# Kernel optimization log

Measured on AMD Instinct MI355X. Metric: run time of the kernel, lower is better.

## Reference

```python
"""Two-layer hybrid backbone for a diffusion / flow-matching generator over latent tokens.

The residual stream holds latent tokens x (BATCH, SEQ, D_MODEL) and context tokens ctx (BATCH, CTX_LEN, D_MODEL).
Both pass through the SAME layer weights. Latent tokens are modulated adaLN-style by SiLU(c) (c: (BATCH, D_MODEL));
context tokens by SiLU(c_ctx) (c_ctx: (D_MODEL,)) through the same per-layer linear map.
Even layers: one combined input projection feeding (A) multi-head latent attention (low-rank q / kv compression,
decoupled rotary key with 2-D axial rotary over the latent grid, QK-norm) and (B) a short gated depthwise
width-3 convolution; head-group outputs are concatenated into one output projection.
Odd layers: (C) Fourier token mixing: per channel group, real part of the orthonormal 2-D DFT over
(positions, group channels), followed by a linear map.
Every layer is followed by a dense SwiGLU FFN. Latent queries attend in one softmax to all latent keys plus all
context keys; context queries attend to context keys only; convolution and Fourier treat the two sequences separately.
Output: latent stream (BATCH, SEQ, D_MODEL).
"""
import jax, jax.numpy as jnp
from jax import lax

D_MODEL = 1024
BATCH = 2
SEQ = 8192
DEPTH = 2

GRID_W = 64
CTX_LEN = 256
N_EVEN = (DEPTH + 1) // 2
N_ODD = DEPTH // 2

MLA_HEADS = 8
QK_NOPE_DIM = 64
QK_ROPE_DIM = 32
QK_HEAD_DIM = QK_NOPE_DIM + QK_ROPE_DIM
V_HEAD_DIM = 64
Q_LORA_RANK = 384
KV_LORA_RANK = 256
QK_SCALE = QK_HEAD_DIM ** -0.5
ROPE_BASE = 10000.0
BLOCK_Q = 128
CONV_GROUPS = 8
CONV_GROUP_DIM = 64
CONV_DIM = CONV_GROUPS * CONV_GROUP_DIM
CONV_WIDTH = 3
CONV_OFFSET = Q_LORA_RANK + KV_LORA_RANK + QK_ROPE_DIM
IN_PROJ_DIM = CONV_OFFSET + 3 * CONV_DIM
MIX_OUT_DIM = MLA_HEADS * V_HEAD_DIM + CONV_DIM
FOURIER_GROUPS = 4
FOURIER_GROUP_DIM = D_MODEL // FOURIER_GROUPS
D_FF = ((8 * D_MODEL + 3 * 256 - 1) // (3 * 256)) * 256
EPS = 1e-6


def rmsnorm(x, g):
    xf = x.astype(jnp.float32)
    y = xf * lax.rsqrt(jnp.mean(xf * xf, axis=-1, keepdims=True) + EPS)
    return (y * g.astype(jnp.float32)).astype(x.dtype)


def axial_angles(T):
    rows = T // GRID_W
    row = jnp.broadcast_to(jnp.arange(rows)[:, None], (rows, GRID_W)).reshape(-1).astype(jnp.float32)
    col = jnp.broadcast_to(jnp.arange(GRID_W)[None, :], (rows, GRID_W)).reshape(-1).astype(jnp.float32)
    half = QK_ROPE_DIM // 2
    inv = 1.0 / (ROPE_BASE ** (jnp.arange(0, half, 2, dtype=jnp.float32) / half))
    return row[:, None] * inv, col[:, None] * inv


def rotate(x, ang):
    cos = jnp.cos(ang)[:, None, :].astype(x.dtype)
    sin = jnp.sin(ang)[:, None, :].astype(x.dtype)
    x1, x2 = jnp.split(x, 2, axis=-1)
    return jnp.concatenate([x1 * cos - x2 * sin, x2 * cos + x1 * sin], axis=-1)


def axial_rope(x, ang_row, ang_col):
    half = QK_ROPE_DIM // 2
    return jnp.concatenate([rotate(x[..., :half], ang_row), rotate(x[..., half:], ang_col)], axis=-1)


def mla_qkv(proj, q_norm_g, kv_norm_g, w_uq, w_ukv, q_gain, k_gain, angles):
    B, T, _ = proj.shape
    cq = proj[..., :Q_LORA_RANK]
    ckv = proj[..., Q_LORA_RANK:Q_LORA_RANK + KV_LORA_RANK]
    k_pe = proj[..., Q_LORA_RANK + KV_LORA_RANK:CONV_OFFSET]
    q = (rmsnorm(cq, q_norm_g) @ w_uq).reshape(B, T, MLA_HEADS, QK_HEAD_DIM)
    kv = (rmsnorm(ckv, kv_norm_g) @ w_ukv).reshape(B, T, MLA_HEADS, QK_NOPE_DIM + V_HEAD_DIM)
    k_nope, v = kv[..., :QK_NOPE_DIM], kv[..., QK_NOPE_DIM:]
    k = jnp.concatenate([k_nope, jnp.broadcast_to(k_pe[:, :, None, :], (B, T, MLA_HEADS, QK_ROPE_DIM))], axis=-1)
    q = rmsnorm(q, q_gain)
    k = rmsnorm(k, k_gain)
    if angles is not None:
        ang_row, ang_col = angles
        q = jnp.concatenate([q[..., :QK_NOPE_DIM], axial_rope(q[..., QK_NOPE_DIM:], ang_row, ang_col)], axis=-1)
        k = jnp.concatenate([k[..., :QK_NOPE_DIM], axial_rope(k[..., QK_NOPE_DIM:], ang_row, ang_col)], axis=-1)
    return q, k, v


def attend(q, k, v):
    s = jnp.einsum('bqhd,bkhd->bhqk', q, k, preferred_element_type=jnp.float32) * QK_SCALE
    p = jax.nn.softmax(s, axis=-1)
    return jnp.einsum('bhqk,bkhd->bqhd', p.astype(v.dtype), v)


def attend_blocked(q, k, v):
    B, S, H, D = q.shape
    nb = S // BLOCK_Q
    qb = q.reshape(B, nb, BLOCK_Q, H, D).transpose(1, 0, 2, 3, 4)
    ob = lax.map(lambda qi: attend(qi, k, v), qb)
    return ob.transpose(1, 0, 2, 3, 4).reshape(B, S, H * V_HEAD_DIM)


def short_conv(p, conv_w):
    b_gate, c_gate, u = jnp.split(p, 3, axis=-1)
    z = c_gate * u
    T = z.shape[1]
    zp = jnp.pad(z, ((0, 0), (1, 1), (0, 0)))
    y = zp[:, 0:T] * conv_w[0] + zp[:, 1:T + 1] * conv_w[1] + zp[:, 2:T + 2] * conv_w[2]
    return b_gate * y


def even_mixer(h_lat, h_ctx, w_in, q_norm_g, kv_norm_g, w_uq, w_ukv, q_gain, k_gain, conv_w, w_o, with_ctx_out):
    B, S, _ = h_lat.shape
    L = h_ctx.shape[1]
    p_lat = h_lat @ w_in
    p_ctx = h_ctx @ w_in
    q_l, k_l, v_l = mla_qkv(p_lat, q_norm_g, kv_norm_g, w_uq, w_ukv, q_gain, k_gain, axial_angles(S))
    q_c, k_c, v_c = mla_qkv(p_ctx, q_norm_g, kv_norm_g, w_uq, w_ukv, q_gain, k_gain, None)
    k_all = jnp.concatenate([k_l, k_c], axis=1)
    v_all = jnp.concatenate([v_l, v_c], axis=1)
    a_l = attend_blocked(q_l, k_all, v_all)
    s_l = short_conv(p_lat[..., CONV_OFFSET:], conv_w)
    out_l = jnp.concatenate([a_l, s_l], axis=-1) @ w_o
    if not with_ctx_out:
        return out_l, None
    a_c = attend(q_c, k_c, v_c).reshape(B, L, MLA_HEADS * V_HEAD_DIM)
    s_c = short_conv(p_ctx[..., CONV_OFFSET:], conv_w)
    out_c = jnp.concatenate([a_c, s_c], axis=-1) @ w_o
    return out_l, out_c


def fourier_mixer(h, w_f):
    B, T, _ = h.shape
    hg = h.astype(jnp.float32).reshape(B, T, FOURIER_GROUPS, FOURIER_GROUP_DIM)
    f = jnp.fft.fft2(hg, axes=(1, 3), norm="ortho").real
    return f.reshape(B, T, D_MODEL).astype(h.dtype) @ w_f


def swiglu(h, w1, w3, w2):
    return (jax.nn.silu(h @ w1) * (h @ w3)) @ w2


def ada(cvec, w, b):
    return jnp.split(jax.nn.silu(cvec) @ w + b, 6, axis=-1)


def setup_inputs(seed: int = 0) -> dict:
    key = jax.random.key(seed)
    ks = jax.random.split(key, 24)
    nrm = jax.random.normal
    f32 = jnp.float32
    D = D_MODEL
    return {
        "x": nrm(ks[0], (BATCH, SEQ, D), f32),
        "c": nrm(ks[1], (BATCH, D), f32),
        "ctx": nrm(ks[2], (BATCH, CTX_LEN, D), f32),
        "c_ctx": nrm(ks[3], (D,), f32),
        "ada_w": nrm(ks[4], (DEPTH, D, 6 * D), f32) * D ** -0.5,
        "ada_b": nrm(ks[5], (DEPTH, 6 * D), f32) * 0.01,
        "norm1_g": 1.0 + 0.02 * nrm(ks[6], (DEPTH, D), f32),
        "norm2_g": 1.0 + 0.02 * nrm(ks[7], (DEPTH, D), f32),
        "w_in": nrm(ks[8], (N_EVEN, D, IN_PROJ_DIM), f32) * D ** -0.5,
        "q_norm_g": 1.0 + 0.02 * nrm(ks[9], (N_EVEN, Q_LORA_RANK), f32),
        "kv_norm_g": 1.0 + 0.02 * nrm(ks[10], (N_EVEN, KV_LORA_RANK), f32),
        "w_uq": nrm(ks[11], (N_EVEN, Q_LORA_RANK, MLA_HEADS * QK_HEAD_DIM), f32) * Q_LORA_RANK ** -0.5,
        "w_ukv": nrm(ks[12], (N_EVEN, KV_LORA_RANK, MLA_HEADS * (QK_NOPE_DIM + V_HEAD_DIM)), f32) * KV_LORA_RANK ** -0.5,
        "q_gain": 1.0 + 0.02 * nrm(ks[13], (N_EVEN, QK_HEAD_DIM), f32),
        "k_gain": 1.0 + 0.02 * nrm(ks[14], (N_EVEN, QK_HEAD_DIM), f32),
        "conv_w": nrm(ks[15], (N_EVEN, CONV_WIDTH, CONV_DIM), f32) * CONV_WIDTH ** -0.5,
        "w_o": nrm(ks[16], (N_EVEN, MIX_OUT_DIM, D), f32) * MIX_OUT_DIM ** -0.5,
        "w_fourier": nrm(ks[17], (N_ODD, D, D), f32) * D ** -0.5,
        "ffn_w1": nrm(ks[18], (DEPTH, D, D_FF), f32) * D ** -0.5,
        "ffn_w3": nrm(ks[19], (DEPTH, D, D_FF), f32) * D ** -0.5,
        "ffn_w2": nrm(ks[20], (DEPTH, D_FF, D), f32) * D_FF ** -0.5,
    }


def reference(x, c, ctx, c_ctx, ada_w, ada_b, norm1_g, norm2_g, w_in, q_norm_g, kv_norm_g, w_uq, w_ukv,
              q_gain, k_gain, conv_w, w_o, w_fourier, ffn_w1, ffn_w3, ffn_w2):
    for i in range(DEPTH):
        last = i == DEPTH - 1
        j = i // 2
        sh1, sc1, g1, sh2, sc2, g2 = [m[:, None, :] for m in ada(c, ada_w[i], ada_b[i])]
        csh1, csc1, cg1, csh2, csc2, cg2 = ada(c_ctx, ada_w[i], ada_b[i])
        h_l = rmsnorm(x, norm1_g[i]) * (1 + sc1) + sh1
        if i % 2 == 0:
            h_c = rmsnorm(ctx, norm1_g[i]) * (1 + csc1) + csh1
            out_l, out_c = even_mixer(h_l, h_c, w_in[j], q_norm_g[j], kv_norm_g[j], w_uq[j], w_ukv[j],
                                      q_gain[j], k_gain[j], conv_w[j], w_o[j], not last)
        else:
            out_l = fourier_mixer(h_l, w_fourier[j])
            out_c = None
            if not last:
                h_c = rmsnorm(ctx, norm1_g[i]) * (1 + csc1) + csh1
                out_c = fourier_mixer(h_c, w_fourier[j])
        x = x + g1 * out_l
        x = x + g2 * swiglu(rmsnorm(x, norm2_g[i]) * (1 + sc2) + sh2, ffn_w1[i], ffn_w3[i], ffn_w2[i])
        if not last:
            ctx = ctx + cg1 * out_c
            ctx = ctx + cg2 * swiglu(rmsnorm(ctx, norm2_g[i]) * (1 + csc2) + csh2, ffn_w1[i], ffn_w3[i], ffn_w2[i])
    return x
```

## Files before the change

kernel.hip:

```cpp
#include <hip/hip_runtime.h>
#include <hip/hip_cooperative_groups.h>
#include <cstdio>
#include <cstdint>
namespace cg = cooperative_groups;
#ifndef PROBE_SYNC
#define PROBE_SYNC 1
#endif
#ifndef PROBE_ATTN
#define PROBE_ATTN 1
#endif
#ifndef PROBE_FFNUP
#define PROBE_FFNUP 1
#endif

#define LAS __attribute__((address_space(3)))
typedef unsigned short bf16_t;
typedef short bf16x8 __attribute__((ext_vector_type(8)));
typedef short s16x4 __attribute__((ext_vector_type(4)));
typedef float f32x4 __attribute__((ext_vector_type(4)));
typedef float f32x16 __attribute__((ext_vector_type(16)));
typedef unsigned u32x4 __attribute__((ext_vector_type(4)));
typedef unsigned u32x2 __attribute__((ext_vector_type(2)));
typedef float f32x2 __attribute__((ext_vector_type(2)));

constexpr int DM = 1024, SEQ = 8192, ML = 16384, MC = 512, MT = ML + MC;
constexpr int NINP = 2304, NIN = 2208, QR = 384, KVR = 256, NH = 8, DQK = 96, DFF = 2816, NKEY = 8448;
constexpr float EPS = 1e-6f;
constexpr float QSC = 0.10206207261596575f * 1.4426950408889634f;

constexpr size_t MiB = 1u << 20;
constexpr size_t WS_MOD = 1 * MiB;
constexpr size_t WS_WIN = 2 * MiB;
constexpr size_t WS_WUQ = WS_WIN + (size_t)NINP * 1024 * 2;
constexpr size_t WS_WUKV = WS_WUQ + (size_t)768 * 384 * 2;
constexpr size_t WS_WO = WS_WUKV + (size_t)1024 * 256 * 2;
constexpr size_t WS_WF = WS_WO + 2 * MiB;
constexpr size_t WS_WC = WS_WF + 2 * MiB;
constexpr size_t WS_D256 = WS_WC + 4 * MiB;
constexpr size_t WS_W1D = WS_D256 + 262144;
constexpr size_t WS_W2D = WS_W1D + 131072;
constexpr size_t WS_W13 = WS_W2D + 65536;
constexpr size_t W13_BYTES = (size_t)2 * DFF * 1024 * 2;
constexpr size_t WS_W2 = WS_W13 + 2 * W13_BYTES;
constexpr size_t W2_BYTES = (size_t)1024 * DFF * 2;
constexpr size_t WS_WEND = WS_W2 + 2 * W2_BYTES;
static_assert(WS_WEND <= 56 * MiB, "weights");
constexpr size_t WS_A = 56 * MiB;
constexpr size_t WS_B = 89 * MiB;
constexpr size_t WS_Q = WS_B;
constexpr size_t WS_KV = WS_B + 24 * MiB;
constexpr size_t WS_C = 164 * MiB;
constexpr size_t WS_CQN = WS_C;
constexpr size_t WS_CKVN = WS_C + 12 * MiB + 512 * 1024;
constexpr size_t WS_KF = WS_C;
constexpr size_t WS_VT = WS_C + 25 * MiB;
constexpr size_t WS_KPE = 206 * MiB;
constexpr size_t WS_H = WS_B;
constexpr size_t WS_Z1 = WS_B;
constexpr size_t WS_G2 = WS_B + 64 * MiB;
constexpr size_t WS_XB = 218 * MiB;
constexpr size_t WS_END = 256 * MiB;

__device__ __forceinline__ unsigned f2bf(float f) { unsigned u = __builtin_bit_cast(unsigned, f); return (u + 0x7fffu + ((u >> 16) & 1u)) >> 16; }
__device__ __forceinline__ unsigned pk2(float lo, float hi) { return f2bf(lo) | (f2bf(hi) << 16); }
__device__ __forceinline__ float bflo(unsigned w) { return __builtin_bit_cast(float, w << 16); }
__device__ __forceinline__ float bfhi(unsigned w) { return __builtin_bit_cast(float, w & 0xffff0000u); }
__device__ __forceinline__ float bf1(bf16_t h) { return __builtin_bit_cast(float, (unsigned)h << 16); }
__device__ __forceinline__ unsigned cvt_pk_bf16(float lo, float hi) { unsigned r; asm volatile("v_cvt_pk_bf16_f32 %0, %1, %2" : "=v"(r) : "v"(lo), "v"(hi)); return r; }
__device__ __forceinline__ float wave_sum(float v) {
#pragma unroll
    for (int o = 1; o < 64; o <<= 1) v += __shfl_xor(v, o);
    return v;
}
__device__ __forceinline__ float sin_rev(float r) { return __builtin_amdgcn_sinf(r); }
__device__ __forceinline__ float cos_rev(float r) { return __builtin_amdgcn_cosf(r); }
__device__ __forceinline__ float silu_f(float x) { return x * __builtin_amdgcn_rcpf(1.0f + __builtin_amdgcn_exp2f(-1.4426950408889634f * x)); }
#define LDS_WAIT() asm volatile("s_waitcnt lgkmcnt(0)" ::: "memory")

namespace pg8 {
constexpr int BM = 256, BK = 64, HALF = 128, HTB = HALF * BK * 2, STAGE_BYTES = 8 * HTB, NXCD = 8, WGM = 8;
__host__ __device__ __forceinline__ int lds_byte(int r, int c) { const int st = (r >> 4) * 2 + (c >> 5), rr = r & 15, cc = c & 31, ob = rr * 64 + cc * 2; return st * 1024 + (ob ^ (((ob >> 9) & 1) << 5)); }
__host__ __device__ __forceinline__ void stage_rc(int b, int& R, int& C) { const int st = b / 1024, sb = b % 1024, swz = sb ^ (((sb >> 9) & 1) << 5); R = (st >> 1) * 16 + swz / 64; C = (st & 1) * 32 + (swz % 64) / 2; }
__host__ __device__ __forceinline__ int perm32(int rho) { const int n = rho >> 4, i = rho & 15; return 8 * (i >> 2) + 4 * n + (i & 3); }

__device__ __forceinline__ void glds16s(const char* sbase, unsigned voff, unsigned lds_dst) { unsigned keep;
    asm volatile("s_mov_b32 %0, m0\n\ts_mov_b32 m0, %3\n\ts_nop 0\n\tglobal_load_lds_dwordx4 %1, %2\n\ts_mov_b32 m0, %0" : "=&s"(keep) : "v"(voff), "s"(sbase), "s"(lds_dst) : "memory"); }
struct Unit { int pm, pn; };
struct StaticOrder {
    int nM, nN, nwg, G, c;
    __device__ void init(int M, int N, int G_, int c_) { nM = M / BM; nN = N / BM; nwg = nM * nN; G = G_; c = c_; }
    __device__ bool next(int i, Unit& u) const {
        const long L = (long)i * G + c; if (L >= nwg) return false;
        int wgid = (int)L; { const int q = nwg / NXCD, r = nwg % NXCD, xcd = wgid % NXCD, off = wgid / NXCD; wgid = (xcd < r ? xcd * (q + 1) : r * (q + 1) + (xcd - r) * q) + off; }
        const int nig = WGM * nN, gid = wgid / nig, fm = gid * WGM, gsz = (nM - fm) < WGM ? (nM - fm) : WGM;
        u.pm = fm + ((wgid % nig) % gsz); u.pn = (wgid % nig) / gsz; return true;
    }
};
struct ProbStd {
    const char* A; const char* B; int K; unsigned rsA, rsB; size_t hsA, hsB, tsA, tsB;
    __device__ __forceinline__ const char* a_base(const Unit& u) const { return A + (size_t)u.pm * tsA; }
    __device__ __forceinline__ const char* b_base(const Unit& u) const { return B + (size_t)u.pn * tsB; }
};
__device__ __forceinline__ ProbStd make_std(const void* A, int lda, const void* B, int ldb, int K) {
    ProbStd p; p.A = (const char*)A; p.B = (const char*)B; p.K = K; p.rsA = lda * 2; p.rsB = ldb * 2;
    p.hsA = (size_t)128 * lda * 2; p.hsB = (size_t)128 * ldb * 2; p.tsA = 2 * p.hsA; p.tsB = 2 * p.hsB; return p;
}

template <class Epi, class Prob, bool ALIGN_EPI>
__device__ __forceinline__ void gemm_phase(LAS unsigned char* lds, const Prob& P, const StaticOrder& S, const Epi& E) {
    int tid = threadIdx.x; asm volatile("" : "+v"(tid));
    const int wid = __builtin_amdgcn_readfirstlane(tid >> 6), lane = tid & 63, wr = wid >> 2, wc = wid & 3, fr = lane & 15, fq = lane >> 4;
    const int nt = P.K / BK;
    unsigned voffA[2], voffB[2];
#pragma unroll
    for (int i = 0; i < 2; ++i) { int R, C; stage_rc(tid * 16 + i * 8192, R, C); const int Rb = (R & ~31) + perm32(R & 31);
        voffA[i] = (unsigned)R * P.rsA + (unsigned)C * 2u; voffB[i] = (unsigned)Rb * P.rsB + (unsigned)C * 2u; }
    const size_t kstep = (size_t)(BK * 2);
    const size_t hstepA = P.hsA, hstepB = P.hsB;
    const unsigned ldsw = (unsigned)wid * 1024u;
    const unsigned lds0 = (unsigned)(size_t)lds;
    const int aoff = lds_byte(wr * 64 + fr, fq * 8), boff = lds_byte(wc * 32 + fr, fq * 8);
#define PG8_SA(b, h) (((b) * 2 + (h)) * HTB)
#define PG8_SB(b, h) ((4 + (b) * 2 + (h)) * HTB)
#define PG8_STAGE(bufoff, gbase, voff) do { _Pragma("unroll") for (int _i = 0; _i < 2; ++_i) \
        glds16s((gbase), (voff)[_i], lds0 + (unsigned)(bufoff) + ldsw + _i * 8192u); } while (0)
#define PG8_LDA(dst, b, h) do { _Pragma("unroll") for (int m = 0; m < 4; ++m) _Pragma("unroll") for (int k = 0; k < 2; ++k) dst[m][k] = *(const LAS bf16x8*)(lds + PG8_SA(b, h) + aoff + m * 2048 + k * 1024); } while (0)
#define PG8_LDB(dst, b, h) do { _Pragma("unroll") for (int n = 0; n < 2; ++n) _Pragma("unroll") for (int k = 0; k < 2; ++k) dst[n][k] = *(const LAS bf16x8*)(lds + PG8_SB(b, h) + boff + n * 2048 + k * 1024); } while (0)
#define PG8_MMA(ai, bj, At, Bt) do { __builtin_amdgcn_s_setprio(1); _Pragma("unroll") for (int m = 0; m < 4; ++m) _Pragma("unroll") for (int n = 0; n < 2; ++n) _Pragma("unroll") for (int k = 0; k < 2; ++k) \
        acc[ai][bj][m][n] = __builtin_amdgcn_mfma_f32_16x16x32_bf16(Bt[n][k], At[m][k], acc[ai][bj][m][n], 0, 0, 0); __builtin_amdgcn_s_setprio(0); } while (0)
#define PG8_WAIT_V(n) asm volatile("s_waitcnt vmcnt(" #n ")" ::: "memory")
#define PG8_WAIT_L(n) asm volatile("s_waitcnt lgkmcnt(" #n ")" ::: "memory")
#define PG8_BAR __builtin_amdgcn_s_barrier()
#define PG8_SCHED __builtin_amdgcn_sched_barrier(0)
    Unit cur, nxt; int ui = 0;
    if (!S.next(0, cur)) return;
    f32x4 acc[2][2][4][2];
#pragma unroll
    for (int a = 0; a < 2; ++a)
#pragma unroll
        for (int b = 0; b < 2; ++b)
#pragma unroll
            for (int m = 0; m < 4; ++m)
#pragma unroll
                for (int n = 0; n < 2; ++n) acc[a][b][m][n] = (f32x4){0.f, 0.f, 0.f, 0.f};
    bf16x8 At[4][2], B0[2][2], B1[2][2];
    const char* cA = P.a_base(cur); const char* cB = P.b_base(cur);
    PG8_STAGE(PG8_SB(0, 0), cB, voffB); PG8_STAGE(PG8_SB(0, 1), cB + hstepB, voffB); PG8_STAGE(PG8_SA(0, 0), cA, voffA); PG8_STAGE(PG8_SA(0, 1), cA + hstepA, voffA);
    if (wr == 1) PG8_BAR;
    PG8_WAIT_V(2); PG8_BAR;
    PG8_STAGE(PG8_SB(1, 0), cB + kstep, voffB); PG8_STAGE(PG8_SA(1, 0), cA + kstep, voffA); PG8_STAGE(PG8_SB(1, 1), cB + hstepB + kstep, voffB);
    PG8_WAIT_V(6); PG8_BAR;
    for (;;) {
        const bool has_next = S.next(ui + 1, nxt);
        const char* nA = has_next ? P.a_base(nxt) : cA; const char* nB = has_next ? P.b_base(nxt) : cB;
        for (int t = 0; t < nt; t += 2) {
            const bool last = (t == nt - 2);
            const char* a1 = cA + (size_t)(t + 1) * kstep;
            const char* a2 = last ? nA : cA + (size_t)(t + 2) * kstep; const char* b2 = last ? nB : cB + (size_t)(t + 2) * kstep;
            const char* a3 = a2 + kstep; const char* b3 = b2 + kstep;
            PG8_LDB(B0, 0, 0); PG8_LDB(B1, 0, 1); PG8_SCHED; PG8_LDA(At, 0, 0); PG8_STAGE(PG8_SA(1, 1), a1 + hstepA, voffA);
            PG8_WAIT_V(8); PG8_WAIT_L(0); PG8_BAR; PG8_MMA(0, 0, At, B0); PG8_MMA(0, 1, At, B1); PG8_BAR; PG8_SCHED;
            PG8_LDA(At, 0, 1); PG8_STAGE(PG8_SB(0, 0), b2, voffB); PG8_STAGE(PG8_SB(0, 1), b2 + hstepB, voffB); PG8_STAGE(PG8_SA(0, 0), a2, voffA);
            PG8_WAIT_V(8); PG8_WAIT_L(0); PG8_BAR; PG8_MMA(1, 0, At, B0); PG8_MMA(1, 1, At, B1); PG8_BAR; PG8_SCHED;
            PG8_LDB(B0, 1, 0); PG8_LDB(B1, 1, 1); PG8_SCHED; PG8_LDA(At, 1, 0); PG8_STAGE(PG8_SA(0, 1), a2 + hstepA, voffA);
            PG8_WAIT_V(8); PG8_WAIT_L(0); PG8_BAR; PG8_MMA(0, 0, At, B0); PG8_MMA(0, 1, At, B1); PG8_BAR; PG8_SCHED;
            PG8_LDA(At, 1, 1); PG8_STAGE(PG8_SB(1, 0), b3, voffB); PG8_STAGE(PG8_SB(1, 1), b3 + hstepB, voffB); PG8_STAGE(PG8_SA(1, 0), a3, voffA);
            PG8_WAIT_V(8); PG8_WAIT_L(0); PG8_BAR; PG8_MMA(1, 0, At, B0); PG8_MMA(1, 1, At, B1); PG8_BAR; PG8_SCHED;
        }
        if constexpr (ALIGN_EPI) { if (wr == 0) PG8_BAR; }
        { int fr_ = fr, fq_ = fq; asm volatile("" : "+v"(fr_), "+v"(fq_)); E(acc, cur, wr, wc, fr_, fq_); }
        if (!has_next) break;
#pragma unroll
        for (int a = 0; a < 2; ++a)
#pragma unroll
            for (int b = 0; b < 2; ++b)
#pragma unroll
                for (int m = 0; m < 4; ++m)
#pragma unroll
                    for (int n = 0; n < 2; ++n) acc[a][b][m][n] = (f32x4){0.f, 0.f, 0.f, 0.f};
        cur = nxt; cA = nA; cB = nB; ++ui;
        if constexpr (ALIGN_EPI) { if (wr == 1) PG8_BAR; }
    }
    PG8_WAIT_V(0);
    if constexpr (!ALIGN_EPI) { if (wr == 0) PG8_BAR; }
    PG8_BAR;
#undef PG8_SA
#undef PG8_SB
#undef PG8_STAGE
#undef PG8_LDA
#undef PG8_LDB
#undef PG8_MMA
#undef PG8_WAIT_V
#undef PG8_WAIT_L
#undef PG8_BAR
#undef PG8_SCHED
}

typedef f32x4 Acc[2][2][4][2];
struct EpiBf16 {
    bf16_t* O; int ldc;
    __device__ __forceinline__ void operator()(const Acc& acc, const Unit& u, int wr, int wc, int fr, int fq) const {
        const int row0 = u.pm * BM + wr * 64 + fr, col0 = u.pn * BM + wc * 32 + 8 * fq;
#pragma unroll
        for (int ai = 0; ai < 2; ++ai)
#pragma unroll
            for (int m = 0; m < 4; ++m) { bf16_t* rowp = O + (size_t)(row0 + ai * HALF + m * 16) * ldc + col0;
#pragma unroll
                for (int bj = 0; bj < 2; ++bj) { const f32x4 v0 = acc[ai][bj][m][0], v1 = acc[ai][bj][m][1];
                    u32x4 w; w.x = cvt_pk_bf16(v0[0], v0[1]); w.y = cvt_pk_bf16(v0[2], v0[3]); w.z = cvt_pk_bf16(v1[0], v1[1]); w.w = cvt_pk_bf16(v1[2], v1[3]);
                    *(u32x4*)(rowp + bj * HALF) = w; } }
    }
};
__device__ __forceinline__ void ld8(const float* p, f32x4& a, f32x4& b) { a = *(const f32x4*)p; b = *(const f32x4*)(p + 4); }
__device__ __forceinline__ void ld8(const bf16_t* p, f32x4& a, f32x4& b) { const u32x4 w = *(const u32x4*)p; a = (f32x4){bflo(w.x), bfhi(w.x), bflo(w.y), bfhi(w.y)}; b = (f32x4){bflo(w.z), bfhi(w.z), bflo(w.w), bfhi(w.w)}; }
__device__ __forceinline__ void st8(float* p, const f32x4& a, const f32x4& b) { *(f32x4*)p = a; *(f32x4*)(p + 4) = b; }
__device__ __forceinline__ void st8(bf16_t* p, const f32x4& a, const f32x4& b) { u32x4 w; w.x = cvt_pk_bf16(a[0], a[1]); w.y = cvt_pk_bf16(a[2], a[3]); w.z = cvt_pk_bf16(b[0], b[1]); w.w = cvt_pk_bf16(b[2], b[3]); *(u32x4*)p = w; }
template <class TR, class TO> struct EpiResid {
    const TR* res; TO* out; const float* gate0; int gstride;
    __device__ __forceinline__ void operator()(const Acc& acc, const Unit& u, int wr, int wc, int fr, int fq) const {
        const int row0 = u.pm * BM + wr * 64 + fr, col0 = u.pn * BM + wc * 32 + 8 * fq;
        const float* gp = gate0 + (size_t)(u.pm >> 5) * gstride + col0;
        f32x4 g[2][2];
#pragma unroll
        for (int bj = 0; bj < 2; ++bj)
#pragma unroll
            for (int n = 0; n < 2; ++n) g[bj][n] = *(const f32x4*)(gp + bj * HALF + 4 * n);
#pragma unroll
        for (int ai = 0; ai < 2; ++ai)
#pragma unroll
            for (int m = 0; m < 4; ++m) { const size_t off = (size_t)(row0 + ai * HALF + m * 16) * 1024 + col0;
#pragma unroll
                for (int bj = 0; bj < 2; ++bj) { f32x4 r0, r1; ld8(res + off + bj * HALF, r0, r1);
                    st8(out + off + bj * HALF, r0 + g[bj][0] * acc[ai][bj][m][0], r1 + g[bj][1] * acc[ai][bj][m][1]); } }
    }
};
struct EpiSwiglu {
    bf16_t* H;
    __device__ __forceinline__ void operator()(const Acc& acc, const Unit& u, int wr, int wc, int fr, int fq) const {
        const int row0 = u.pm * BM + wr * 64 + fr, col0 = u.pn * HALF + wc * 32 + 8 * fq;
#pragma unroll
        for (int ai = 0; ai < 2; ++ai)
#pragma unroll
            for (int m = 0; m < 4; ++m) { bf16_t* rowp = H + (size_t)(row0 + ai * HALF + m * 16) * DFF + col0;
                f32x4 h0, h1;
#pragma unroll
                for (int j = 0; j < 4; ++j) { h0[j] = silu_f(acc[ai][0][m][0][j]) * acc[ai][1][m][0][j]; h1[j] = silu_f(acc[ai][0][m][1][j]) * acc[ai][1][m][1][j]; }
                u32x4 w; w.x = cvt_pk_bf16(h0[0], h0[1]); w.y = cvt_pk_bf16(h0[2], h0[3]); w.z = cvt_pk_bf16(h1[0], h1[1]); w.w = cvt_pk_bf16(h1[2], h1[3]);
                *(u32x4*)rowp = w; }
    }
};
struct EpiG1 {
    bf16_t* Z1;
    __device__ __forceinline__ void operator()(const Acc& acc, const Unit& u, int wr, int wc, int fr, int fq) const {
        const unsigned b = u.pn >> 5, q = u.pn & 31, ns0 = wc * 32 + 8 * fq;
        const unsigned j0 = u.pm * BM + wr * 64 + fr;
        const unsigned cs = j0 >> 10;
        bf16_t* base = Z1 + ((size_t)(b * 1024u) * 64u * 256u + (size_t)(2u * q) * 256u + cs * 128u + ns0);
#pragma unroll
        for (int ai = 0; ai < 2; ++ai)
#pragma unroll
            for (int m = 0; m < 4; ++m) { const unsigned ch = (j0 + ai * HALF + m * 16) & 1023u; bf16_t* rp = base + (size_t)ch * (64u * 256u);
#pragma unroll
                for (int bj = 0; bj < 2; ++bj) { const f32x4 v0 = acc[ai][bj][m][0], v1 = acc[ai][bj][m][1];
                    u32x4 w; w.x = cvt_pk_bf16(v0[0], v0[1]); w.y = cvt_pk_bf16(v0[2], v0[3]); w.z = cvt_pk_bf16(v1[0], v1[1]); w.w = cvt_pk_bf16(v1[2], v1[3]);
                    *(u32x4*)(rp + bj * 256) = w; }
                asm volatile("" ::: "memory"); }
    }
};
struct EpiG2 {
    bf16_t* G2;
    __device__ __forceinline__ void operator()(const Acc& acc, const Unit& u, int wr, int wc, int fr, int fq) const {
        const unsigned rho00 = u.pn * BM + wc * 32 + 8 * fq;
#pragma unroll
        for (int m = 0; m < 4; ++m) { const unsigned ka = wr * 64 + m * 16 + fr; const float kaf = (float)ka * (1.0f / 8192.0f);
#pragma unroll
            for (int bj = 0; bj < 2; ++bj) { const unsigned rho0 = rho00 + bj * HALF, bc = rho0 >> 6, nf0 = rho0 & 63u;
                bf16_t* dp = G2 + ((size_t)(bc * 128u + ka) * 128u + nf0);
#pragma unroll
                for (int n = 0; n < 2; ++n) { const f32x4 gr = acc[0][bj][m][n], gi = acc[1][bj][m][n]; f32x4 o_r, o_i;
#pragma unroll
                    for (int j = 0; j < 4; ++j) { const float rev = (float)(nf0 + 4 * n + j) * kaf; const float c = cos_rev(rev), s = sin_rev(rev);
                        o_r[j] = gr[j] * c + gi[j] * s; o_i[j] = gi[j] * c - gr[j] * s; }
                    u32x2 wre, wim; wre.x = cvt_pk_bf16(o_r[0], o_r[1]); wre.y = cvt_pk_bf16(o_r[2], o_r[3]); wim.x = cvt_pk_bf16(o_i[0], o_i[1]); wim.y = cvt_pk_bf16(o_i[2], o_i[3]);
                    *(u32x2*)(dp + 4 * n) = wre; *(u32x2*)(dp + 64 + 4 * n) = wim;
                    asm volatile("" ::: "memory"); } } }
    }
};
struct EpiG3 {
    bf16_t* out; const float* gate0; int gstride;
    __device__ __forceinline__ void operator()(const Acc& acc, const Unit& u, int wr, int wc, int fr, int fq) const {
        if (wr != 0) return;
        const int chblk = u.pn & 3, ka = (u.pn >> 2) & 127, b = u.pn >> 9, ch0 = chblk * 256 + wc * 32 + 8 * fq;
        const float* gp = gate0 + (size_t)b * gstride + ch0;
#pragma unroll
        for (int m = 0; m < 4; ++m) { const int kb = m * 16 + fr; const size_t off = ((size_t)b * 8192 + ka + 128 * kb) * 1024 + ch0;
#pragma unroll
            for (int bj = 0; bj < 2; ++bj) { const f32x4 g0 = *(const f32x4*)(gp + bj * HALF), g1 = *(const f32x4*)(gp + bj * HALF + 4); f32x4 r0, r1; ld8(out + off + bj * HALF, r0, r1);
                st8(out + off + bj * HALF, r0 + g0 * acc[0][bj][m][0], r1 + g1 * acc[0][bj][m][1]); } }
    }
};
struct ProbWc {
    const char* WfT; const char* D; int K; unsigned rsA, rsB; size_t hsA, hsB;
    __device__ __forceinline__ const char* a_base(const Unit& u) const { return WfT + ((size_t)(u.pm & 3) * 256 * 1024 + (size_t)u.pn * 256) * 2; }
    __device__ __forceinline__ const char* b_base(const Unit& u) const { return D + (size_t)(u.pm >> 2) * 256 * 256 * 2; }
};
struct ProbG1 {
    const char* WcT; const char* XN; int K; unsigned rsA, rsB; size_t hsA, hsB;
    __device__ __forceinline__ const char* a_base(const Unit& u) const { return WcT + (size_t)u.pm * 256 * 1024 * 2; }
    __device__ __forceinline__ const char* b_base(const Unit& u) const { return XN + ((size_t)(u.pn >> 5) * 8192 + 2 * (u.pn & 31)) * 2048; }
};
struct ProbG3 {
    const char* W2d; const char* G2; int K; unsigned rsA, rsB; size_t hsA, hsB;
    __device__ __forceinline__ const char* a_base(const Unit&) const { return W2d; }
    __device__ __forceinline__ const char* b_base(const Unit& u) const { const int chblk = u.pn & 3, ka = (u.pn >> 2) & 127, b = u.pn >> 9;
        return G2 + (((size_t)(b * 1024 + chblk * 256) * 128 + ka) * 128) * 2; }
};
}

#define RLX_AGENT __ATOMIC_RELAXED, __HIP_MEMORY_SCOPE_AGENT
#define XB_TMO      128
#define XB_XCNT(j)  (256  + 64 * (j))
#define XB_XSUB(j)  (1280 + 64 * (j))
#define XB_XGEN(j)  (2304 + 64 * (j))
#define XB_TOP      3328
#define XB_TOPGEN   3392
#define XCD_BAR_WORDS 3456
#define XB_SPIN_CAP (1u << 18)

__device__ __forceinline__ unsigned xb_ld(unsigned* p)              { return __hip_atomic_load(p, __ATOMIC_RELAXED, __HIP_MEMORY_SCOPE_AGENT); }
__device__ __forceinline__ unsigned xb_add(unsigned* p, unsigned v) { return __hip_atomic_fetch_add(p, v, __ATOMIC_RELAXED, __HIP_MEMORY_SCOPE_AGENT); }
__device__ __forceinline__ unsigned xb_xcc_id() { return (unsigned)__builtin_amdgcn_s_getreg((3 << 11) | 20) & 0xFu; }
#define XB_SPIN(cond, bar) do { unsigned _sp = 0; while (cond) { __builtin_amdgcn_s_sleep(1); \
    if ((++_sp & 255u) == 0u) { if (xb_ld(&(bar)[XB_TMO])) break; if (_sp > XB_SPIN_CAP) { atomicAdd(&(bar)[XB_TMO], 1u); break; } } } } while (0)

struct XcdBarrier {
    unsigned* bar; unsigned x;
    volatile LAS unsigned* st;
};

__device__ __forceinline__ XcdBarrier xcd_barrier_post(unsigned* bar, volatile LAS unsigned* st) {
    XcdBarrier b; b.bar = bar; b.x = xb_xcc_id(); b.st = st;
    if (threadIdx.x == 0) (void)xb_add(&bar[XB_XCNT(b.x)], 1u);
    return b;
}
__device__ __forceinline__ void xcd_barrier_complete(unsigned* bar, unsigned x, unsigned& nloc, unsigned& nx) {
    const unsigned G = gridDim.x * gridDim.y * gridDim.z;
    unsigned sum, cnt, mine, sp = 0u;
    for (;;) {
        sum = 0u; cnt = 0u; mine = 0u;
#pragma unroll
        for (unsigned j = 0; j < 16; ++j) { const unsigned c = xb_ld(&bar[XB_XCNT(j)]); sum += c; cnt += (c > 0u) ? 1u : 0u; mine = (j == x) ? c : mine; }
        if (sum == G) break;
        __builtin_amdgcn_s_sleep(1);
        if ((++sp & 255u) == 0u) { if (xb_ld(&bar[XB_TMO])) break; if (sp > XB_SPIN_CAP) { atomicAdd(&bar[XB_TMO], 1u); break; } }
    }
    nloc = mine > 0u ? mine : 1u; nx = cnt > 0u ? cnt : 1u;
}

__device__ __forceinline__ void xcd_barrier(const XcdBarrier& b) {
    asm volatile("s_waitcnt vmcnt(0)" ::: "memory");
    __syncthreads();
    if (threadIdx.x == 0) {
        unsigned* bar = b.bar;
        __builtin_amdgcn_s_waitcnt(0);
        unsigned nloc = b.st[0], nx = b.st[1];
        if (nloc == 0u) { xcd_barrier_complete(bar, b.x, nloc, nx); b.st[0] = nloc; b.st[1] = nx; }
        const unsigned old = xb_add(&bar[XB_XSUB(b.x)], 1u);
        const unsigned gen = old / nloc;
        if (old + 1u == (gen + 1u) * nloc) {
            __builtin_amdgcn_fence(__ATOMIC_RELEASE, "agent");
            asm volatile("s_waitcnt vmcnt(0)" ::: "memory");
            const unsigned og = xb_add(&bar[XB_TOP], 1u);
            const unsigned tg = og / nx;
            if (og + 1u == (tg + 1u) * nx) xb_add(&bar[XB_TOPGEN], 1u);
            else XB_SPIN(xb_ld(&bar[XB_TOPGEN]) == tg, bar);
            __builtin_amdgcn_fence(__ATOMIC_ACQUIRE, "agent");
            xb_add(&bar[XB_XGEN(b.x)], 1u);
            asm volatile("s_waitcnt vmcnt(0)" ::: "memory");
        } else {
            XB_SPIN(xb_ld(&bar[XB_XGEN(b.x)]) == gen, bar);
            __builtin_amdgcn_fence(__ATOMIC_ACQUIRE, "agent");
            asm volatile("s_waitcnt vmcnt(0)" ::: "memory");
        }
    }
    __syncthreads();
}
struct Args {
    const float* in[21]; float* out; unsigned char* ws;
};
constexpr int NWAVES = 8, NTHR = 512;
constexpr int LDS_BYTES = 147456;

__device__ __forceinline__ void ada_item(const Args& a, int item, LAS unsigned char* lds, int tid, int lane, int wave) {
    const int layer = item / 96, n0 = (item % 96) * 64;
    LAS float* sil = (LAS float*)lds; LAS float* red = sil + 3072;
    const float* c = a.in[1]; const float* cc = a.in[3];
    for (int i = tid; i < 3072; i += NTHR) { const int v = i >> 10, k = i & 1023; const float cv = (v < 2) ? c[v * 1024 + k] : cc[k]; sil[i] = cv / (1.0f + __expf(-cv)); }
    __syncthreads();
    const float* W = a.in[4] + (size_t)layer * 1024 * 6144 + n0 + lane;
    float a0 = 0.f, a1 = 0.f, a2 = 0.f; const int k0 = wave * 128;
#pragma unroll 8
    for (int kk = 0; kk < 128; ++kk) { const int k = k0 + kk; const float w = W[(size_t)k * 6144]; a0 += sil[k] * w; a1 += sil[1024 + k] * w; a2 += sil[2048 + k] * w; }
    red[(wave * 3 + 0) * 64 + lane] = a0; red[(wave * 3 + 1) * 64 + lane] = a1; red[(wave * 3 + 2) * 64 + lane] = a2;
    __syncthreads();
    if (tid < 192) { const int v = tid >> 6, l = tid & 63; float s = a.in[5][layer * 6144 + n0 + l];
#pragma unroll
        for (int w = 0; w < 8; ++w) s += red[(w * 3 + v) * 64 + l];
        ((float*)(a.ws + WS_MOD))[(layer * 3 + v) * 6144 + n0 + l] = s; }
    __syncthreads();
}
__device__ __forceinline__ void transpose_item(const float* W, int N, bf16_t* WT, int ldk, int k0, int n0, int drow0, LAS float* scr, int lane) {
#pragma unroll 8
    for (int i = 0; i < 32; ++i) { const int kk = 2 * i + (lane >> 5); scr[kk * 33 + (lane & 31)] = W[(size_t)(k0 + kk) * N + n0 + (lane & 31)]; }
    LDS_WAIT(); asm volatile("" ::: "memory");
    const int c = lane & 7;
#pragma unroll
    for (int j = 0; j < 4; ++j) { const int n = (lane >> 3) + 8 * j; const LAS float* s = scr + (8 * c) * 33 + n;
        u32x4 o; o.x = pk2(s[0 * 33], s[1 * 33]); o.y = pk2(s[2 * 33], s[3 * 33]); o.z = pk2(s[4 * 33], s[5 * 33]); o.w = pk2(s[6 * 33], s[7 * 33]);
        *(u32x4*)(WT + (size_t)(drow0 + n) * ldk + k0 + 8 * c) = o; }
    LDS_WAIT(); asm volatile("" ::: "memory");
}
__device__ __forceinline__ void p0_prologue(const Args& a, LAS unsigned char* lds, int tid, int lane, int wave) {
    asm volatile("" : "+v"(lane), "+v"(tid));
    unsigned char* ws = a.ws;
    if (blockIdx.x < 192) ada_item(a, blockIdx.x, lds, tid, lane, wave);
    LAS float* scr = (LAS float*)(lds + wave * 16384);
    const int gw = blockIdx.x * NWAVES + wave, NGW = gridDim.x * NWAVES;
    constexpr int I_IN = 16 * 69, I_UQ = 6 * 24, I_UKV = 4 * 32, I_O = 512, I_F = 512, I_13 = 16 * 88, I_2 = 44 * 32;
    constexpr int NITEMS = I_IN + I_UQ + I_UKV + I_O + I_F + 2 * (2 * I_13 + I_2);
    for (int it = gw; it < NITEMS; it += NGW) {
        int r = it;
        if (r < I_IN) { const int kb = r / 69, nb = r % 69; transpose_item(a.in[8], NIN, (bf16_t*)(ws + WS_WIN), 1024, 64 * kb, 32 * nb, 32 * nb, scr, lane); continue; } r -= I_IN;
        if (r < I_UQ) { const int kb = r / 24, nb = r % 24; transpose_item(a.in[11], 768, (bf16_t*)(ws + WS_WUQ), 384, 64 * kb, 32 * nb, 32 * nb, scr, lane); continue; } r -= I_UQ;
        if (r < I_UKV) { const int kb = r / 32, nb = r % 32; transpose_item(a.in[12], 1024, (bf16_t*)(ws + WS_WUKV), 256, 64 * kb, 32 * nb, 32 * nb, scr, lane); continue; } r -= I_UKV;
        if (r < I_O) { const int kb = r / 32, nb = r % 32; transpose_item(a.in[16], 1024, (bf16_t*)(ws + WS_WO), 1024, 64 * kb, 32 * nb, 32 * nb, scr, lane); continue; } r -= I_O;
        if (r < I_F) { const int kb = r / 32, nb = r % 32; transpose_item(a.in[17], 1024, (bf16_t*)(ws + WS_WF), 1024, 64 * kb, 32 * nb, 32 * nb, scr, lane); continue; } r -= I_F;
        const int layer = r / (2 * I_13 + I_2); r -= layer * (2 * I_13 + I_2);
        if (r < 2 * I_13) { const int s = r / I_13; r -= s * I_13; const int kb = r / 88, nb = r % 88, n0 = 32 * nb;
            transpose_item(a.in[s ? 19 : 18] + (size_t)layer * 1024 * DFF, DFF, (bf16_t*)(ws + WS_W13 + layer * W13_BYTES), 1024, 64 * kb, n0, 256 * (n0 >> 7) + 128 * s + (n0 & 127), scr, lane); continue; }
        r -= 2 * I_13;
        { const int kb = r / 32, nb = r % 32; transpose_item(a.in[20] + (size_t)layer * DFF * 1024, 1024, (bf16_t*)(ws + WS_W2 + layer * W2_BYTES), DFF, 64 * kb, 32 * nb, 32 * nb, scr, lane); }
    }
    const int gt = blockIdx.x * NTHR + tid, NGT = gridDim.x * NTHR;
    { unsigned* z = (unsigned*)(ws + WS_WIN + (size_t)NIN * 1024 * 2); for (int i = gt; i < 96 * 1024 / 2; i += NGT) z[i] = 0u; }
    { bf16_t* d = (bf16_t*)(ws + WS_D256);
      for (int i = gt; i < 131072; i += NGT) { const int cs = i >> 16, c = (i >> 8) & 255, cp = i & 255; const float rev = (float)((c * cp) & 255) * (1.0f / 256.0f);
          const float v = cs ? -sin_rev(rev) : cos_rev(rev); d[i] = (bf16_t)f2bf(v * 0.0625f); } }
    { bf16_t* d = (bf16_t*)(ws + WS_W1D);
      for (int i = gt; i < 65536; i += NGT) { const int row = i >> 8, col = i & 255, ro = row >> 7, ka = row & 127, ri = col >> 7, n = col & 127; const float rev = (float)((n * ka) & 127) * (1.0f / 128.0f);
          const float c = cos_rev(rev), s = sin_rev(rev); const float v = (ro == 0) ? (ri == 0 ? c : s) : (ri == 0 ? -s : c); d[i] = (bf16_t)f2bf(v * 0.08838834764831845f); } }
    { bf16_t* d = (bf16_t*)(ws + WS_W2D);
      for (int i = gt; i < 32768; i += NGT) { const int row = i >> 7, col = i & 127, ri = col >> 6, n2 = col & 63; float v = 0.f;
          if (row < 64) { const float rev = (float)((n2 * row) & 63) * (1.0f / 64.0f); v = (ri == 0 ? cos_rev(rev) : sin_rev(rev)) * 0.125f; }
          d[i] = (bf16_t)f2bf(v); } }
}

__device__ __forceinline__ void norm_row(const float* xrow, bf16_t* orow, const float* g, const float* sc, const float* sh, int lane) {
    const f32x4* xr = (const f32x4*)xrow + lane;
    f32x4 v[4]; float s = 0.f;
#pragma unroll
    for (int j = 0; j < 4; ++j) { v[j] = xr[64 * j]; s += (v[j].x * v[j].x + v[j].y * v[j].y) + (v[j].z * v[j].z + v[j].w * v[j].w); }
    const float rstd = rsqrtf(wave_sum(s) * (1.0f / 1024.0f) + EPS);
    u32x2* o8 = (u32x2*)orow + lane;
#pragma unroll
    for (int j = 0; j < 4; ++j) { const f32x4 gg = ((const f32x4*)g)[64 * j + lane], cc = ((const f32x4*)sc)[64 * j + lane], hh = ((const f32x4*)sh)[64 * j + lane];
        const f32x4 y = v[j] * rstd * gg * (cc + 1.0f) + hh; u32x2 w; w.x = pk2(y.x, y.y); w.y = pk2(y.z, y.w); o8[64 * j] = w; }
}
__device__ __forceinline__ void norm_pass(const float* src, int nrows, bf16_t* dst, const float* g, const float* mod, int sh_chunk, int vfixed, int lane, int wave) {
    asm volatile("" : "+v"(lane));
    const int gw = blockIdx.x * NWAVES + wave, NGW = gridDim.x * NWAVES;
    for (int r = gw; r < nrows; r += NGW) { const int v = vfixed >= 0 ? vfixed : (r >> 13); const float* mv = mod + v * 6144 + sh_chunk * 1024;
        norm_row(src + (size_t)r * 1024, dst + (size_t)r * 1024, g, mv + 1024, mv, lane); }
}

__device__ __forceinline__ void norm_row_b(const bf16_t* xrow, bf16_t* orow, const float* g, const float* sc, const float* sh, int lane) {
    f32x4 v[4]; pg8::ld8(xrow + lane * 8, v[0], v[1]); pg8::ld8(xrow + 512 + lane * 8, v[2], v[3]); float s = 0.f;
#pragma unroll
    for (int j = 0; j < 4; ++j) s += (v[j].x * v[j].x + v[j].y * v[j].y) + (v[j].z * v[j].z + v[j].w * v[j].w);
    const float rstd = rsqrtf(wave_sum(s) * (1.0f / 1024.0f) + EPS);
#pragma unroll
    for (int hh = 0; hh < 2; ++hh) { const int c = hh * 512 + lane * 8; f32x4 y[2];
#pragma unroll
        for (int k = 0; k < 2; ++k) { const f32x4 gg = *(const f32x4*)(g + c + 4 * k), cc = *(const f32x4*)(sc + c + 4 * k), h4 = *(const f32x4*)(sh + c + 4 * k); y[k] = v[2 * hh + k] * rstd * gg * (cc + 1.0f) + h4; }
        pg8::st8(orow + c, y[0], y[1]); }
}
__device__ __forceinline__ void norm_pass_b(const bf16_t* src, int nrows, bf16_t* dst, const float* g, const float* mod, int sh_chunk, int lane, int wave) {
    asm volatile("" : "+v"(lane));
    const int gw = blockIdx.x * NWAVES + wave, NGW = gridDim.x * NWAVES;
    for (int r = gw; r < nrows; r += NGW) { const float* mv = mod + (r >> 13) * 6144 + sh_chunk * 1024;
        norm_row_b(src + (size_t)r * 1024, dst + (size_t)r * 1024, g, mv + 1024, mv, lane); }
}

__device__ __forceinline__ float sumsq8(u32x4 c) { float s = 0.f;
#pragma unroll
    for (int i = 0; i < 4; ++i) { const float a = bflo(c[i]), b = bfhi(c[i]); s += a * a + b * b; } return s; }
__device__ __forceinline__ u32x4 scale8(u32x4 c, float r, const float* g) { const f32x4 g0 = *(const f32x4*)g, g1 = *(const f32x4*)(g + 4); u32x4 o;
    o.x = pk2(bflo(c.x) * r * g0.x, bfhi(c.x) * r * g0.y); o.y = pk2(bflo(c.y) * r * g0.z, bfhi(c.y) * r * g0.w);
    o.z = pk2(bflo(c.z) * r * g1.x, bfhi(c.z) * r * g1.y); o.w = pk2(bflo(c.w) * r * g1.z, bfhi(c.w) * r * g1.w); return o; }
__device__ __forceinline__ void prep1_pass(const Args& a, int lane, int wave) {
    asm volatile("" : "+v"(lane));
    unsigned char* ws = a.ws;
    const bf16_t* P = (const bf16_t*)(ws + WS_B); bf16_t* CQN = (bf16_t*)(ws + WS_CQN); bf16_t* CKVN = (bf16_t*)(ws + WS_CKVN); bf16_t* KPE = (bf16_t*)(ws + WS_KPE); bf16_t* MIX = (bf16_t*)(ws + WS_A);
    const float* qg = a.in[9]; const float* kvg = a.in[10]; const float* cw = a.in[15];
    f32x4 w0[2], w1[2], w2[2];
#pragma unroll
    for (int i = 0; i < 2; ++i) { w0[i] = *(const f32x4*)(cw + 8 * lane + 4 * i); w1[i] = *(const f32x4*)(cw + 512 + 8 * lane + 4 * i); w2[i] = *(const f32x4*)(cw + 1024 + 8 * lane + 4 * i); }
    const int gw = blockIdx.x * NWAVES + wave, NGW = gridDim.x * NWAVES;
    for (int r = gw; r < MT; r += NGW) {
        const bf16_t* pr = P + (size_t)r * NINP;
        const u32x4 c1 = *(const u32x4*)(pr + lane * 8);
        u32x4 c2 = (u32x4){0u, 0u, 0u, 0u}; if (lane < 20) c2 = *(const u32x4*)(pr + 512 + lane * 8);
        const float ss1 = sumsq8(c1), ss2 = sumsq8(c2);
        const float sq = wave_sum(lane < 48 ? ss1 : 0.f);
        const float skv = wave_sum((lane >= 48 ? ss1 : 0.f) + (lane < 16 ? ss2 : 0.f));
        const float rq = rsqrtf(sq * (1.0f / 384.0f) + EPS), rkv = rsqrtf(skv * (1.0f / 256.0f) + EPS);
        if (lane < 48) *(u32x4*)(CQN + (size_t)r * QR + 8 * lane) = scale8(c1, rq, qg + 8 * lane);
        else *(u32x4*)(CKVN + (size_t)r * KVR + 8 * (lane - 48)) = scale8(c1, rkv, kvg + 8 * (lane - 48));
        if (lane < 16) *(u32x4*)(CKVN + (size_t)r * KVR + 128 + 8 * lane) = scale8(c2, rkv, kvg + 128 + 8 * lane);
        else if (lane < 20) *(u32x4*)(KPE + (size_t)r * 32 + 8 * (lane - 16)) = c2;
        if (r < ML) {
            const int t = r & (SEQ - 1);
            const bf16_t* cb = pr + 672 + 8 * lane;
            const u32x4 bg = *(const u32x4*)cb, cg0 = *(const u32x4*)(cb + 512), u0 = *(const u32x4*)(cb + 1024);
            u32x4 cgm = (u32x4){0u, 0u, 0u, 0u}, um = cgm, cgp = cgm, up = cgm;
            if (t > 0) { cgm = *(const u32x4*)(cb - NINP + 512); um = *(const u32x4*)(cb - NINP + 1024); }
            if (t < SEQ - 1) { cgp = *(const u32x4*)(cb + NINP + 512); up = *(const u32x4*)(cb + NINP + 1024); }
            u32x4 o;
#pragma unroll
            for (int i = 0; i < 4; ++i) {
                const float zl_m = bflo(cgm[i]) * bflo(um[i]), zh_m = bfhi(cgm[i]) * bfhi(um[i]);
                const float zl_0 = bflo(cg0[i]) * bflo(u0[i]), zh_0 = bfhi(cg0[i]) * bfhi(u0[i]);
                const float zl_p = bflo(cgp[i]) * bflo(up[i]), zh_p = bfhi(cgp[i]) * bfhi(up[i]);
                const int e = 2 * i;
                const float yl = zl_m * w0[e >> 2][e & 3] + zl_0 * w1[e >> 2][e & 3] + zl_p * w2[e >> 2][e & 3];
                const float yh = zh_m * w0[(e + 1) >> 2][(e + 1) & 3] + zh_0 * w1[(e + 1) >> 2][(e + 1) & 3] + zh_p * w2[(e + 1) >> 2][(e + 1) & 3];
                o[i] = pk2(bflo(bg[i]) * yl, bfhi(bg[i]) * yh);
            }
            *(u32x4*)(MIX + (size_t)r * 1024 + 512 + 8 * lane) = o;
        }
    }
}

__device__ __forceinline__ void prep2_pass(const Args& a, LAS unsigned char* lds, int tid, int lane, int wave) {
    asm volatile("" : "+v"(lane), "+v"(tid));
    unsigned char* ws = a.ws;
    bf16_t* Q = (bf16_t*)(ws + WS_Q); const bf16_t* KV = (const bf16_t*)(ws + WS_KV); const bf16_t* KPE = (const bf16_t*)(ws + WS_KPE);
    bf16_t* Kf = (bf16_t*)(ws + WS_KF); bf16_t* Vt = (bf16_t*)(ws + WS_VT);
    const float* qgain = a.in[13]; const float* kgain = a.in[14];
    const int head = lane >> 3, sub = lane & 7;
    const float inv = __builtin_amdgcn_exp2f(-(float)sub * 1.6609640474436813f) * 0.15915494309189535f;
    float qgn[8], kgn[8], qgp[4], kgp[4];
#pragma unroll
    for (int e = 0; e < 8; ++e) { qgn[e] = qgain[8 * sub + e] * QSC; kgn[e] = kgain[8 * sub + e]; }
#pragma unroll
    for (int i = 0; i < 4; ++i) { qgp[i] = qgain[64 + sub + 8 * i] * QSC; kgp[i] = kgain[64 + sub + 8 * i]; }
    for (int blk = blockIdx.x; blk < MT / 64; blk += gridDim.x) {
        const int r0 = blk * 64; const bool latent = blk < 256;
        const int b = latent ? (blk >> 7) : ((blk - 256) >> 2);
        const int key0 = latent ? ((blk & 127) * 64) : (SEQ + ((blk - 256) & 3) * 64);
#pragma unroll
        for (int i = 0; i < 8; ++i) { const int id = tid + 512 * i, row = id >> 6, cc = id & 63, h = cc >> 3, part = cc & 7;
            const u32x4 v = *(const u32x4*)(KV + (size_t)(r0 + row) * 1024 + h * 128 + 64 + part * 8);
            *(LAS u32x4*)(lds + row * 1024 + cc * 16) = v; }
        for (int i = 0; i < 8; ++i) {
            const int r = r0 + 8 * wave + i, kl = 8 * wave + i;
            float cr = 1.f, sr = 0.f, ccol = 1.f, scol = 0.f;
            if (latent) { const int t = r & (SEQ - 1); const float ar = (float)(t >> 6) * inv, ac = (float)(t & 63) * inv;
                cr = cos_rev(ar - floorf(ar)); sr = sin_rev(ar - floorf(ar)); ccol = cos_rev(ac - floorf(ac)); scol = sin_rev(ac - floorf(ac)); }
            const bf16_t* kpe = KPE + (size_t)r * 32;
            if (latent) {
                bf16_t* qp = Q + (size_t)r * 768 + head * 96;
                const u32x4 nv = *(const u32x4*)(qp + 8 * sub);
                float pe[4];
#pragma unroll
                for (int j = 0; j < 4; ++j) pe[j] = bf1(qp[64 + sub + 8 * j]);
                float ss = sumsq8(nv) + (pe[0] * pe[0] + pe[1] * pe[1]) + (pe[2] * pe[2] + pe[3] * pe[3]);
                ss += __shfl_xor(ss, 1); ss += __shfl_xor(ss, 2); ss += __shfl_xor(ss, 4);
                const float rs = rsqrtf(ss * (1.0f / 96.0f) + EPS);
                u32x4 o; o.x = pk2(bflo(nv.x) * rs * qgn[0], bfhi(nv.x) * rs * qgn[1]); o.y = pk2(bflo(nv.y) * rs * qgn[2], bfhi(nv.y) * rs * qgn[3]);
                o.z = pk2(bflo(nv.z) * rs * qgn[4], bfhi(nv.z) * rs * qgn[5]); o.w = pk2(bflo(nv.w) * rs * qgn[6], bfhi(nv.w) * rs * qgn[7]);
                *(u32x4*)(qp + 8 * sub) = o;
                const float p0 = pe[0] * rs * qgp[0], p1 = pe[1] * rs * qgp[1], p2 = pe[2] * rs * qgp[2], p3 = pe[3] * rs * qgp[3];
                qp[64 + sub] = (bf16_t)f2bf(p0 * cr - p1 * sr); qp[72 + sub] = (bf16_t)f2bf(p1 * cr + p0 * sr);
                qp[80 + sub] = (bf16_t)f2bf(p2 * ccol - p3 * scol); qp[88 + sub] = (bf16_t)f2bf(p3 * ccol + p2 * scol);
            }
            {
                const u32x4 nv = *(const u32x4*)(KV + (size_t)r * 1024 + head * 128 + 8 * sub);
                float pe[4];
#pragma unroll
                for (int j = 0; j < 4; ++j) pe[j] = bf1(kpe[sub + 8 * j]);
                float ss = sumsq8(nv) + (pe[0] * pe[0] + pe[1] * pe[1]) + (pe[2] * pe[2] + pe[3] * pe[3]);
                ss += __shfl_xor(ss, 1); ss += __shfl_xor(ss, 2); ss += __shfl_xor(ss, 4);
                const float rs = rsqrtf(ss * (1.0f / 96.0f) + EPS);
                bf16_t* kp = Kf + ((size_t)(b * NH + head) * NKEY + key0 + kl) * DQK;
                u32x4 o; o.x = pk2(bflo(nv.x) * rs * kgn[0], bfhi(nv.x) * rs * kgn[1]); o.y = pk2(bflo(nv.y) * rs * kgn[2], bfhi(nv.y) * rs * kgn[3]);
                o.z = pk2(bflo(nv.z) * rs * kgn[4], bfhi(nv.z) * rs * kgn[5]); o.w = pk2(bflo(nv.w) * rs * kgn[6], bfhi(nv.w) * rs * kgn[7]);
                *(u32x4*)(kp + 8 * sub) = o;
                const float p0 = pe[0] * rs * kgp[0], p1 = pe[1] * rs * kgp[1], p2 = pe[2] * rs * kgp[2], p3 = pe[3] * rs * kgp[3];
                kp[64 + sub] = (bf16_t)f2bf(p0 * cr - p1 * sr); kp[72 + sub] = (bf16_t)f2bf(p1 * cr + p0 * sr);
                kp[80 + sub] = (bf16_t)f2bf(p2 * ccol - p3 * scol); kp[88 + sub] = (bf16_t)f2bf(p3 * ccol + p2 * scol);
            }
        }
        __syncthreads();
        { const int h = tid >> 6, d = tid & 63; bf16_t* vp = Vt + ((size_t)(b * NH + h) * 64 + d) * NKEY + key0;
#pragma unroll
          for (int i = 0; i < 8; ++i) { unsigned short e[8];
#pragma unroll
              for (int k = 0; k < 8; ++k) e[k] = *(const LAS unsigned short*)(lds + (8 * i + k) * 1024 + tid * 2);
              u32x4 o; o.x = e[0] | ((unsigned)e[1] << 16); o.y = e[2] | ((unsigned)e[3] << 16); o.z = e[4] | ((unsigned)e[5] << 16); o.w = e[6] | ((unsigned)e[7] << 16);
              *(u32x4*)(vp + 8 * i) = o; } }
        __syncthreads();
    }
}

__device__ __forceinline__ float attn_rowmax(const f32x16& p0, const f32x16& p1) {
    float a = __builtin_fmaxf(__builtin_fmaxf(p0[0], p0[1]), p1[0]), b = __builtin_fmaxf(__builtin_fmaxf(p0[2], p0[3]), p1[1]);
    a = __builtin_fmaxf(__builtin_fmaxf(a, p1[2]), p1[3]);
#pragma unroll
    for (int r = 4; r < 16; r += 4) { a = __builtin_fmaxf(__builtin_fmaxf(a, p0[r]), p0[r + 1]); b = __builtin_fmaxf(__builtin_fmaxf(b, p0[r + 2]), p0[r + 3]);
        a = __builtin_fmaxf(__builtin_fmaxf(a, p1[r]), p1[r + 1]); b = __builtin_fmaxf(__builtin_fmaxf(b, p1[r + 2]), p1[r + 3]); }
    const float mx = __builtin_fmaxf(a, b);
    auto rr = __builtin_amdgcn_permlane32_swap(__float_as_uint(mx), __float_as_uint(mx), false, false);
    return __builtin_fmaxf(__uint_as_float(rr[0]), __uint_as_float(rr[1]));
}
__device__ __forceinline__ void attn_phase(const Args& a, LAS unsigned char* lds, int tid, int lane, int wid) {
    asm volatile("" : "+v"(lane), "+v"(tid));
    unsigned char* ws = a.ws;
    const bf16_t* Q = (const bf16_t*)(ws + WS_Q); const char* Kf = (const char*)(ws + WS_KF); const char* Vt = (const char*)(ws + WS_VT); bf16_t* MIX = (bf16_t*)(ws + WS_A);
    constexpr int NS = 4, KSLOT = 13312, VBASE = NS * KSLOT, VSLOT = 8192, NT = NKEY / 64;
    constexpr float THR = 8.0f;
    const int q = lane & 31, hi = lane >> 5;
    const int xcd = blockIdx.x & 7, l = blockIdx.x >> 3;
    const unsigned lds0 = (unsigned)(size_t)lds;
    unsigned koff[2];
#pragma unroll
    for (int i = 0; i < 2; ++i) { const int p = 64 * (wid + 8 * i) + lane, row = p / 13, c = p % 13, r31 = row & 31;
        const int key = (row & 32) + ((r31 & 19) | ((r31 & 4) << 1) | ((r31 & 8) >> 1)); koff[i] = (unsigned)(key * 192 + (c < 12 ? c : 11) * 16); }
    const bool k2 = wid < 5;
    unsigned voffv; { const int d = 8 * wid + (lane >> 3), cp = lane & 7, c = cp ^ ((d >> 1) & 7); voffv = (unsigned)(d * (NKEY * 2) + c * 16); }
    const unsigned kdst0 = lds0 + (unsigned)wid * 1024u, kdst1 = lds0 + (unsigned)(wid + 8) * 1024u, vdst = lds0 + VBASE + (unsigned)wid * 1024u;
    const int kro = q * 208 + hi * 16;
    int vro[4];
#pragma unroll
    for (int s = 0; s < 4; ++s) vro[s] = VBASE + q * 128 + (((2 * s + hi) ^ ((q >> 1) & 7)) * 16);
#define DMA_K(tile, slot) do { const char* kb_ = Kh + (size_t)(tile) * (64 * 192); pg8::glds16s(kb_, koff[0], kdst0 + (slot) * KSLOT); if (k2) pg8::glds16s(kb_, koff[1], kdst1 + (slot) * KSLOT); } while (0)
#define DMA_V(tile, slot) pg8::glds16s(Vh + (size_t)(tile) * 128, voffv, vdst + (slot) * VSLOT)
#define SBAR() __builtin_amdgcn_sched_barrier(0)
#define EXP2(P, R) do { P[R] = __builtin_amdgcn_exp2f(P[R]); P[R + 1] = __builtin_amdgcn_exp2f(P[R + 1]); rs2 += (f32x2){P[R], P[R + 1]}; } while (0)
#define PKP(P, B) __builtin_bit_cast(bf16x8, (u32x4){cvt_pk_bf16(P[B], P[B + 1]), cvt_pk_bf16(P[B + 2], P[B + 3]), cvt_pk_bf16(P[B + 4], P[B + 5]), cvt_pk_bf16(P[B + 6], P[B + 7])})
    for (int it = 0; it < 2; ++it) {
        const int bh = 2 * xcd + it, b = bh >> 3, h = bh & 7, qb = l;
        const size_t qrow = (size_t)b * SEQ + qb * 256 + wid * 32 + q;
        const char* Kh = Kf + (size_t)bh * NKEY * 192; const char* Vh = Vt + (size_t)bh * 64 * NKEY * 2;
        DMA_K(0, 0); DMA_K(1, 1); DMA_V(0, 0); DMA_K(2, 2); DMA_V(1, 1); DMA_K(3, 3); DMA_V(2, 2);
        bf16x8 qf[6];
#pragma unroll
        for (int d0 = 0; d0 < 6; ++d0) qf[d0] = *(const bf16x8*)(Q + qrow * 768 + h * 96 + d0 * 16 + hi * 8);
        asm volatile("s_waitcnt vmcnt(0) lgkmcnt(0)\n\ts_barrier" ::: "memory");
        f32x16 pc0 = {}, pc1 = {};
#pragma unroll
        for (int d0 = 0; d0 < 6; ++d0) {
            const bf16x8 a0 = *(const LAS bf16x8*)(lds + kro + d0 * 32), a1 = *(const LAS bf16x8*)(lds + kro + 32 * 208 + d0 * 32);
            pc0 = __builtin_amdgcn_mfma_f32_32x32x16_bf16(a0, qf[d0], pc0, 0, 0, 0); pc1 = __builtin_amdgcn_mfma_f32_32x32x16_bf16(a1, qf[d0], pc1, 0, 0, 0);
        }
        float m = attn_rowmax(pc0, pc1), lsum = 0.f;
#pragma unroll
        for (int r = 0; r < 16; ++r) { pc0[r] -= m; pc1[r] -= m; }
        f32x16 o0 = {}, o1 = {};
        f32x2 rs2 = (f32x2){0.f, 0.f};
        asm volatile("s_waitcnt lgkmcnt(0)\n\ts_barrier" ::: "memory");
        for (int t = 0; t < NT; ++t) {
            { const int tk = (t + 4 < NT) ? t + 4 : NT - 1, tv = (t + 3 < NT) ? t + 3 : NT - 1; DMA_K(tk, t & 3); DMA_V(tv, (t + 3) & 3); }
            const float mx = attn_rowmax(pc0, pc1);
            if (__builtin_expect(__any(mx > THR), 0)) {
                const float dl = __builtin_fmaxf(mx, 0.f); m += dl; const float al = __builtin_amdgcn_exp2f(-dl); lsum *= al; rs2 *= al;
#pragma unroll
                for (int r = 0; r < 16; ++r) { pc0[r] -= dl; pc1[r] -= dl; o0[r] *= al; o1[r] *= al; }
            }
            SBAR();
            const LAS unsigned char* kn = lds + ((t + 1) & 3) * KSLOT + kro;
            bf16x8 kfa[6], kfb[6];
#pragma unroll
            for (int d0 = 0; d0 < 3; ++d0) { kfa[2 * d0] = *(const LAS bf16x8*)(kn + d0 * 32); kfa[2 * d0 + 1] = *(const LAS bf16x8*)(kn + 32 * 208 + d0 * 32); }
            SBAR();
            f32x16 pn0, pn1; const float nm = -m;
#pragma unroll
            for (int r = 0; r < 16; ++r) { pn0[r] = nm; pn1[r] = nm; }
            pn0 = __builtin_amdgcn_mfma_f32_32x32x16_bf16(kfa[0], qf[0], pn0, 0, 0, 0); EXP2(pc0, 0); SBAR();
#pragma unroll
            for (int d0 = 3; d0 < 6; ++d0) { kfb[2 * (d0 - 3)] = *(const LAS bf16x8*)(kn + d0 * 32); kfb[2 * (d0 - 3) + 1] = *(const LAS bf16x8*)(kn + 32 * 208 + d0 * 32); }
            SBAR();
            pn1 = __builtin_amdgcn_mfma_f32_32x32x16_bf16(kfa[1], qf[0], pn1, 0, 0, 0); EXP2(pc0, 2); SBAR();
            pn0 = __builtin_amdgcn_mfma_f32_32x32x16_bf16(kfa[2], qf[1], pn0, 0, 0, 0); EXP2(pc0, 4); EXP2(pc0, 6); SBAR();
            pn1 = __builtin_amdgcn_mfma_f32_32x32x16_bf16(kfa[3], qf[1], pn1, 0, 0, 0); EXP2(pc0, 8); SBAR();
            pn0 = __builtin_amdgcn_mfma_f32_32x32x16_bf16(kfa[4], qf[2], pn0, 0, 0, 0); EXP2(pc0, 10); EXP2(pc0, 12); SBAR();
            pn1 = __builtin_amdgcn_mfma_f32_32x32x16_bf16(kfa[5], qf[2], pn1, 0, 0, 0); EXP2(pc0, 14); SBAR();
            const LAS unsigned char* vb = lds + (t & 3) * VSLOT;
            bf16x8 va[8];
#pragma unroll
            for (int s = 0; s < 4; ++s) { va[2 * s] = *(const LAS bf16x8*)(vb + vro[s]); va[2 * s + 1] = *(const LAS bf16x8*)(vb + vro[s] + 32 * 128); }
            SBAR();
            pn0 = __builtin_amdgcn_mfma_f32_32x32x16_bf16(kfb[0], qf[3], pn0, 0, 0, 0); EXP2(pc1, 0); EXP2(pc1, 2); SBAR();
            pn1 = __builtin_amdgcn_mfma_f32_32x32x16_bf16(kfb[1], qf[3], pn1, 0, 0, 0); EXP2(pc1, 4); SBAR();
            pn0 = __builtin_amdgcn_mfma_f32_32x32x16_bf16(kfb[2], qf[4], pn0, 0, 0, 0); EXP2(pc1, 6); EXP2(pc1, 8); SBAR();
            pn1 = __builtin_amdgcn_mfma_f32_32x32x16_bf16(kfb[3], qf[4], pn1, 0, 0, 0); EXP2(pc1, 10); SBAR();
            pn0 = __builtin_amdgcn_mfma_f32_32x32x16_bf16(kfb[4], qf[5], pn0, 0, 0, 0); EXP2(pc1, 12); SBAR();
            pn1 = __builtin_amdgcn_mfma_f32_32x32x16_bf16(kfb[5], qf[5], pn1, 0, 0, 0); EXP2(pc1, 14); SBAR();
            { const bf16x8 pb0 = PKP(pc0, 0);
              o0 = __builtin_amdgcn_mfma_f32_32x32x16_bf16(va[0], pb0, o0, 0, 0, 0); o1 = __builtin_amdgcn_mfma_f32_32x32x16_bf16(va[1], pb0, o1, 0, 0, 0);
              const bf16x8 pb1 = PKP(pc0, 8);
              o0 = __builtin_amdgcn_mfma_f32_32x32x16_bf16(va[2], pb1, o0, 0, 0, 0); o1 = __builtin_amdgcn_mfma_f32_32x32x16_bf16(va[3], pb1, o1, 0, 0, 0);
              const bf16x8 pb2 = PKP(pc1, 0);
              o0 = __builtin_amdgcn_mfma_f32_32x32x16_bf16(va[4], pb2, o0, 0, 0, 0); o1 = __builtin_amdgcn_mfma_f32_32x32x16_bf16(va[5], pb2, o1, 0, 0, 0);
              const bf16x8 pb3 = PKP(pc1, 8);
              o0 = __builtin_amdgcn_mfma_f32_32x32x16_bf16(va[6], pb3, o0, 0, 0, 0); o1 = __builtin_amdgcn_mfma_f32_32x32x16_bf16(va[7], pb3, o1, 0, 0, 0); }
            if (k2) asm volatile("s_waitcnt vmcnt(6) lgkmcnt(0)\n\ts_barrier" ::: "memory");
            else asm volatile("s_waitcnt vmcnt(4) lgkmcnt(0)\n\ts_barrier" ::: "memory");
            pc0 = pn0; pc1 = pn1;
        }
        lsum += rs2.x + rs2.y;
        const float lt = lsum + __shfl_xor(lsum, 32); const float il = 1.0f / lt;
        bf16_t* op = MIX + qrow * 1024 + h * 64 + 4 * hi;
#pragma unroll
        for (int g = 0; g < 4; ++g) {
            u32x2 w0, w1; w0.x = cvt_pk_bf16(o0[4 * g] * il, o0[4 * g + 1] * il); w0.y = cvt_pk_bf16(o0[4 * g + 2] * il, o0[4 * g + 3] * il);
            w1.x = cvt_pk_bf16(o1[4 * g] * il, o1[4 * g + 1] * il); w1.y = cvt_pk_bf16(o1[4 * g + 2] * il, o1[4 * g + 3] * il);
            *(u32x2*)(op + 8 * g) = w0; *(u32x2*)(op + 32 + 8 * g) = w1;
        }
        asm volatile("s_waitcnt vmcnt(0) lgkmcnt(0)\n\ts_barrier" ::: "memory");
    }
#undef DMA_K
#undef DMA_V
#undef SBAR
#undef EXP2
#undef PKP
}

__global__ void __launch_bounds__(NTHR, 2) fwd_kernel(Args a) {
    extern __shared__ __attribute__((aligned(16))) unsigned char lds_raw[];
    LAS unsigned char* lds = (LAS unsigned char*)lds_raw;
    cg::grid_group grid = cg::this_grid();
    unsigned* barw = (unsigned*)a.ws;
    volatile LAS unsigned* bst = (volatile LAS unsigned*)(lds_raw + 131072 + 64);
    if (threadIdx.x < 2) bst[threadIdx.x] = 0u;
    if (blockIdx.x == 0) for (int i = threadIdx.x; i < XCD_BAR_WORDS; i += NTHR) barw[i] = 0u;
    __syncthreads();
    XcdBarrier xbar; xbar.bar = barw; xbar.x = 0; xbar.st = bst;
#define GSYNC() do { for (int s_ = 0; s_ < PROBE_SYNC; ++s_) xcd_barrier(xbar); } while (0)
    const int tid = threadIdx.x, lane = tid & 63, wave = __builtin_amdgcn_readfirstlane(tid >> 6);
    const int G = gridDim.x, cu = blockIdx.x;
    unsigned char* ws = a.ws;
    const float* mod = (const float*)(ws + WS_MOD);
    bf16_t* XN = (bf16_t*)(ws + WS_A);
    bf16_t* XB = (bf16_t*)(ws + WS_XB);

    p0_prologue(a, lds, tid, lane, wave);
    grid.sync();
    xbar = xcd_barrier_post(barw, bst);
    norm_pass(a.in[0], ML, XN, a.in[6], mod, 0, -1, lane, wave);
    norm_pass(a.in[2], MC, XN + (size_t)ML * 1024, a.in[6], mod, 0, 2, lane, wave);
    GSYNC();
    { pg8::ProbStd p = pg8::make_std(XN, 1024, ws + WS_WIN, 1024, 1024); pg8::StaticOrder S; S.init(MT, NINP, G, cu);
      pg8::EpiBf16 E{(bf16_t*)(ws + WS_B), NINP}; pg8::gemm_phase<pg8::EpiBf16, pg8::ProbStd, true>(lds, p, S, E); }
    { pg8::ProbWc p{(const char*)(ws + WS_WF), (const char*)(ws + WS_D256), 256, 1024 * 2, 256 * 2, (size_t)128 * 1024 * 2, (size_t)128 * 256 * 2};
      pg8::StaticOrder S; S.init(2048, 1024, G, (cu + 32) & 255);
      pg8::EpiBf16 E{(bf16_t*)(ws + WS_WC), 1024}; pg8::gemm_phase<pg8::EpiBf16, pg8::ProbWc, true>(lds, p, S, E); }
    GSYNC();
    prep1_pass(a, lane, wave);
    GSYNC();
    { pg8::ProbStd p = pg8::make_std(ws + WS_CQN, QR, ws + WS_WUQ, QR, QR); pg8::StaticOrder S; S.init(ML, 768, G, cu);
      pg8::EpiBf16 E{(bf16_t*)(ws + WS_Q), 768}; pg8::gemm_phase<pg8::EpiBf16, pg8::ProbStd, true>(lds, p, S, E); }
    { pg8::ProbStd p = pg8::make_std(ws + WS_CKVN, KVR, ws + WS_WUKV, KVR, KVR); pg8::StaticOrder S; S.init(MT, 1024, G, (cu + 64) & 255);
      pg8::EpiBf16 E{(bf16_t*)(ws + WS_KV), 1024}; pg8::gemm_phase<pg8::EpiBf16, pg8::ProbStd, true>(lds, p, S, E); }
    GSYNC();
    prep2_pass(a, lds, tid, lane, wave);
    GSYNC();
    for (int p_ = 0; p_ < PROBE_ATTN; ++p_) attn_phase(a, lds, tid, lane, wave);
    GSYNC();
    { pg8::ProbStd p = pg8::make_std(ws + WS_A, 1024, ws + WS_WO, 1024, 1024); pg8::StaticOrder S; S.init(ML, 1024, G, cu);
      typedef pg8::EpiResid<float, bf16_t> EP; EP E{a.in[0], XB, mod + 2 * 1024, 6144}; pg8::gemm_phase<EP, pg8::ProbStd, true>(lds, p, S, E); }
    GSYNC();
#pragma unroll
    for (int layer = 0; layer < 2; ++layer) {
        const float* modl = mod + layer * 3 * 6144;
        if (layer == 1) {
            norm_pass_b(XB, ML, XN, a.in[6] + 1024, modl, 0, lane, wave);
            GSYNC();
            { pg8::ProbG1 p{(const char*)(ws + WS_WC), (const char*)XN, 1024, 1024 * 2, 64 * 2048, (size_t)128 * 1024 * 2, (size_t)2048};
              pg8::StaticOrder S; S.init(2048, 16384, G, cu);
              pg8::EpiG1 E{(bf16_t*)(ws + WS_Z1)}; pg8::gemm_phase<pg8::EpiG1, pg8::ProbG1, true>(lds, p, S, E); }
            GSYNC();
            { pg8::ProbStd p = pg8::make_std(ws + WS_W1D, 256, ws + WS_Z1, 256, 256); pg8::StaticOrder S; S.init(256, 131072, G, cu);
              pg8::EpiG2 E{(bf16_t*)(ws + WS_G2)}; pg8::gemm_phase<pg8::EpiG2, pg8::ProbStd, true>(lds, p, S, E); }
            GSYNC();
            { pg8::ProbG3 p{(const char*)(ws + WS_W2D), (const char*)(ws + WS_G2), 128, 128 * 2, 128 * 128 * 2, (size_t)128 * 128 * 2, (size_t)128 * 128 * 128 * 2};
              pg8::StaticOrder S; S.init(256, 262144, G, cu);
              pg8::EpiG3 E{XB, modl + 2 * 1024, 6144}; pg8::gemm_phase<pg8::EpiG3, pg8::ProbG3, true>(lds, p, S, E); }
            GSYNC();
        }
        norm_pass_b(XB, ML, XN, a.in[7] + layer * 1024, modl, 3, lane, wave);
        GSYNC();
        { pg8::ProbStd p = pg8::make_std(XN, 1024, ws + WS_W13 + layer * W13_BYTES, 1024, 1024); pg8::StaticOrder S; S.init(ML, 2 * DFF, G, cu);
          pg8::EpiSwiglu E{(bf16_t*)(ws + WS_H)}; for (int p_ = 0; p_ < PROBE_FFNUP; ++p_) pg8::gemm_phase<pg8::EpiSwiglu, pg8::ProbStd, true>(lds, p, S, E); }
        GSYNC();
        { pg8::ProbStd p = pg8::make_std(ws + WS_H, DFF, ws + WS_W2 + layer * W2_BYTES, DFF, DFF); pg8::StaticOrder S; S.init(ML, 1024, G, cu);
          if (layer == 0) { typedef pg8::EpiResid<bf16_t, bf16_t> EP; EP E{XB, XB, modl + 5 * 1024, 6144}; pg8::gemm_phase<EP, pg8::ProbStd, true>(lds, p, S, E); }
          else { typedef pg8::EpiResid<bf16_t, float> EP; EP E{XB, a.out, modl + 5 * 1024, 6144}; pg8::gemm_phase<EP, pg8::ProbStd, true>(lds, p, S, E); } }
        if (layer == 0) GSYNC();
    }
}

extern "C" void kernel_launch(void* const* d_in, const int* in_sizes, int n_in, void* d_out, int out_size, void* d_ws, size_t ws_size, hipStream_t stream) {
    static int grid = 0;
    if (grid == 0) {
        if (n_in != 21 || out_size != ML * DM || ws_size < WS_END) { fprintf(stderr, "kernel_launch: unexpected problem (n_in %d out %d ws %zu)\n", n_in, out_size, ws_size); grid = -1; return; }
        int dev = 0, cus = 0, per_cu = 0;
        (void)hipGetDevice(&dev);
        (void)hipDeviceGetAttribute(&cus, hipDeviceAttributeMultiprocessorCount, dev);
        (void)hipFuncSetAttribute((const void*)fwd_kernel, hipFuncAttributeMaxDynamicSharedMemorySize, LDS_BYTES);
        (void)hipOccupancyMaxActiveBlocksPerMultiprocessor(&per_cu, (const void*)fwd_kernel, NTHR, LDS_BYTES);
        (void)hipGetLastError();
        grid = 256;
        if (cus < 256 || per_cu < 1) fprintf(stderr, "kernel_launch: cus %d per_cu %d\n", cus, per_cu);
    }
    if (grid < 0) return;
    Args a{};
    for (int i = 0; i < 21; ++i) a.in[i] = (const float*)d_in[i];
    a.out = (float*)d_out; a.ws = (unsigned char*)d_ws;
    void* args[] = {&a};
    hipError_t e = hipLaunchCooperativeKernel((const void*)fwd_kernel, dim3(grid), dim3(NTHR), args, LDS_BYTES, stream);
    if (e != hipSuccess) fprintf(stderr, "cooperative launch failed: %s\n", hipGetErrorString(e));
}
```

Baseline: 1.410 ms.

## Fold q/kv norms into weights, drop prep1 pass, restructure Fourier G3 and attention loop

Removes the separate prep1 pass. The q/kv RMSNorm gains are folded into the up-projection weights at prologue time, and the q/kv up-projection GEMMs read the input-projection output directly with a padded row stride. The rms scale is applied later in prep2, and the conv pass is merged into the same barrier interval. The Fourier stage-3 GEMM now uses a block-diagonal 256x512 DFT matrix so each unit covers four positions, and the attention inner loop is unrolled two tiles per trip with ping-pong registers. Also hoists the norm-pass modulation loads, replaces the startup grid.sync with a host memset of the barrier words, and trims the workspace layout; together these trade extra complexity for fewer passes and barriers.

```diff
diff --git a/kernel.hip b/kernel.hip
--- a/kernel.hip
+++ b/kernel.hip
@@ -39,22 +39,19 @@
 constexpr size_t WS_D256 = WS_WC + 4 * MiB;
 constexpr size_t WS_W1D = WS_D256 + 262144;
 constexpr size_t WS_W2D = WS_W1D + 131072;
-constexpr size_t WS_W13 = WS_W2D + 65536;
+constexpr size_t WS_W13 = WS_W2D + 262144;
 constexpr size_t W13_BYTES = (size_t)2 * DFF * 1024 * 2;
 constexpr size_t WS_W2 = WS_W13 + 2 * W13_BYTES;
 constexpr size_t W2_BYTES = (size_t)1024 * DFF * 2;
 constexpr size_t WS_WEND = WS_W2 + 2 * W2_BYTES;
-static_assert(WS_WEND <= 56 * MiB, "weights");
-constexpr size_t WS_A = 56 * MiB;
-constexpr size_t WS_B = 89 * MiB;
-constexpr size_t WS_Q = WS_B;
-constexpr size_t WS_KV = WS_B + 24 * MiB;
-constexpr size_t WS_C = 164 * MiB;
-constexpr size_t WS_CQN = WS_C;
-constexpr size_t WS_CKVN = WS_C + 12 * MiB + 512 * 1024;
-constexpr size_t WS_KF = WS_C;
-constexpr size_t WS_VT = WS_C + 25 * MiB;
-constexpr size_t WS_KPE = 206 * MiB;
+static_assert(WS_WEND <= 52 * MiB, "weights");
+constexpr size_t WS_A = 52 * MiB;
+constexpr int PLD = 2208;
+constexpr size_t WS_B = 85 * MiB;
+constexpr size_t WS_Q = 157 * MiB;
+constexpr size_t WS_KV = 181 * MiB;
+constexpr size_t WS_KF = 214 * MiB;
+constexpr size_t WS_VT = 239 * MiB;
 constexpr size_t WS_H = WS_B;
 constexpr size_t WS_Z1 = WS_B;
 constexpr size_t WS_G2 = WS_B + 64 * MiB;
@@ -198,7 +195,7 @@
 
 typedef f32x4 Acc[2][2][4][2];
 struct EpiBf16 {
-    bf16_t* O; int ldc;
+    bf16_t* O; int ldc; int ncols;
     __device__ __forceinline__ void operator()(const Acc& acc, const Unit& u, int wr, int wc, int fr, int fq) const {
         const int row0 = u.pm * BM + wr * 64 + fr, col0 = u.pn * BM + wc * 32 + 8 * fq;
 #pragma unroll
@@ -208,7 +205,7 @@
 #pragma unroll
                 for (int bj = 0; bj < 2; ++bj) { const f32x4 v0 = acc[ai][bj][m][0], v1 = acc[ai][bj][m][1];
                     u32x4 w; w.x = cvt_pk_bf16(v0[0], v0[1]); w.y = cvt_pk_bf16(v0[2], v0[3]); w.z = cvt_pk_bf16(v1[0], v1[1]); w.w = cvt_pk_bf16(v1[2], v1[3]);
-                    *(u32x4*)(rowp + bj * HALF) = w; } }
+                    if (col0 + bj * HALF < ncols) *(u32x4*)(rowp + bj * HALF) = w; } }
     }
 };
 __device__ __forceinline__ void ld8(const float* p, f32x4& a, f32x4& b) { a = *(const f32x4*)p; b = *(const f32x4*)(p + 4); }
@@ -289,14 +286,21 @@
 struct EpiG3 {
     bf16_t* out; const float* gate0; int gstride;
     __device__ __forceinline__ void operator()(const Acc& acc, const Unit& u, int wr, int wc, int fr, int fq) const {
-        if (wr != 0) return;
-        const int chblk = u.pn & 3, ka = (u.pn >> 2) & 127, b = u.pn >> 9, ch0 = chblk * 256 + wc * 32 + 8 * fq;
+        const int chblk = u.pn & 3, kag = (u.pn >> 2) & 31, b = u.pn >> 7, ch0 = chblk * 256 + wc * 32 + 8 * fq;
         const float* gp = gate0 + (size_t)b * gstride + ch0;
-#pragma unroll
-        for (int m = 0; m < 4; ++m) { const int kb = m * 16 + fr; const size_t off = ((size_t)b * 8192 + ka + 128 * kb) * 1024 + ch0;
-#pragma unroll
-            for (int bj = 0; bj < 2; ++bj) { const f32x4 g0 = *(const f32x4*)(gp + bj * HALF), g1 = *(const f32x4*)(gp + bj * HALF + 4); f32x4 r0, r1; ld8(out + off + bj * HALF, r0, r1);
-                st8(out + off + bj * HALF, r0 + g0 * acc[0][bj][m][0], r1 + g1 * acc[0][bj][m][1]); } }
+        f32x4 g[2][2];
+#pragma unroll
+        for (int bj = 0; bj < 2; ++bj)
+#pragma unroll
+            for (int n = 0; n < 2; ++n) g[bj][n] = *(const f32x4*)(gp + bj * HALF + 4 * n);
+#pragma unroll
+        for (int ai = 0; ai < 2; ++ai)
+#pragma unroll
+            for (int m = 0; m < 4; ++m) { const int r = ai * HALF + wr * 64 + m * 16 + fr, s = r >> 6, kb = r & 63;
+                const size_t off = ((size_t)b * 8192 + 4 * kag + s + 128 * kb) * 1024 + ch0;
+#pragma unroll
+                for (int bj = 0; bj < 2; ++bj) { f32x4 r0, r1; ld8(out + off + bj * HALF, r0, r1);
+                    st8(out + off + bj * HALF, r0 + g[bj][0] * acc[ai][bj][m][0], r1 + g[bj][1] * acc[ai][bj][m][1]); } }
     }
 };
 struct ProbWc {
@@ -312,8 +316,8 @@
 struct ProbG3 {
     const char* W2d; const char* G2; int K; unsigned rsA, rsB; size_t hsA, hsB;
     __device__ __forceinline__ const char* a_base(const Unit&) const { return W2d; }
-    __device__ __forceinline__ const char* b_base(const Unit& u) const { const int chblk = u.pn & 3, ka = (u.pn >> 2) & 127, b = u.pn >> 9;
-        return G2 + (((size_t)(b * 1024 + chblk * 256) * 128 + ka) * 128) * 2; }
+    __device__ __forceinline__ const char* b_base(const Unit& u) const { const int chblk = u.pn & 3, kag = (u.pn >> 2) & 31, b = u.pn >> 7;
+        return G2 + (((size_t)(b * 1024 + chblk * 256) * 128 + 4 * kag) * 128) * 2; }
 };
 }
 
@@ -409,9 +413,9 @@
         ((float*)(a.ws + WS_MOD))[(layer * 3 + v) * 6144 + n0 + l] = s; }
     __syncthreads();
 }
-__device__ __forceinline__ void transpose_item(const float* W, int N, bf16_t* WT, int ldk, int k0, int n0, int drow0, LAS float* scr, int lane) {
+__device__ __forceinline__ void transpose_item(const float* W, int N, bf16_t* WT, int ldk, int k0, int n0, int drow0, LAS float* scr, int lane, const float* kscale = nullptr) {
 #pragma unroll 8
-    for (int i = 0; i < 32; ++i) { const int kk = 2 * i + (lane >> 5); scr[kk * 33 + (lane & 31)] = W[(size_t)(k0 + kk) * N + n0 + (lane & 31)]; }
+    for (int i = 0; i < 32; ++i) { const int kk = 2 * i + (lane >> 5); float w = W[(size_t)(k0 + kk) * N + n0 + (lane & 31)]; if (kscale) w *= kscale[k0 + kk]; scr[kk * 33 + (lane & 31)] = w; }
     LDS_WAIT(); asm volatile("" ::: "memory");
     const int c = lane & 7;
 #pragma unroll
@@ -431,8 +435,8 @@
     for (int it = gw; it < NITEMS; it += NGW) {
         int r = it;
         if (r < I_IN) { const int kb = r / 69, nb = r % 69; transpose_item(a.in[8], NIN, (bf16_t*)(ws + WS_WIN), 1024, 64 * kb, 32 * nb, 32 * nb, scr, lane); continue; } r -= I_IN;
-        if (r < I_UQ) { const int kb = r / 24, nb = r % 24; transpose_item(a.in[11], 768, (bf16_t*)(ws + WS_WUQ), 384, 64 * kb, 32 * nb, 32 * nb, scr, lane); continue; } r -= I_UQ;
-        if (r < I_UKV) { const int kb = r / 32, nb = r % 32; transpose_item(a.in[12], 1024, (bf16_t*)(ws + WS_WUKV), 256, 64 * kb, 32 * nb, 32 * nb, scr, lane); continue; } r -= I_UKV;
+        if (r < I_UQ) { const int kb = r / 24, nb = r % 24; transpose_item(a.in[11], 768, (bf16_t*)(ws + WS_WUQ), 384, 64 * kb, 32 * nb, 32 * nb, scr, lane, a.in[9]); continue; } r -= I_UQ;
+        if (r < I_UKV) { const int kb = r / 32, nb = r % 32; transpose_item(a.in[12], 1024, (bf16_t*)(ws + WS_WUKV), 256, 64 * kb, 32 * nb, 32 * nb, scr, lane, a.in[10]); continue; } r -= I_UKV;
         if (r < I_O) { const int kb = r / 32, nb = r % 32; transpose_item(a.in[16], 1024, (bf16_t*)(ws + WS_WO), 1024, 64 * kb, 32 * nb, 32 * nb, scr, lane); continue; } r -= I_O;
         if (r < I_F) { const int kb = r / 32, nb = r % 32; transpose_item(a.in[17], 1024, (bf16_t*)(ws + WS_WF), 1024, 64 * kb, 32 * nb, 32 * nb, scr, lane); continue; } r -= I_F;
         const int layer = r / (2 * I_13 + I_2); r -= layer * (2 * I_13 + I_2);
@@ -450,8 +454,8 @@
       for (int i = gt; i < 65536; i += NGT) { const int row = i >> 8, col = i & 255, ro = row >> 7, ka = row & 127, ri = col >> 7, n = col & 127; const float rev = (float)((n * ka) & 127) * (1.0f / 128.0f);
           const float c = cos_rev(rev), s = sin_rev(rev); const float v = (ro == 0) ? (ri == 0 ? c : s) : (ri == 0 ? -s : c); d[i] = (bf16_t)f2bf(v * 0.08838834764831845f); } }
     { bf16_t* d = (bf16_t*)(ws + WS_W2D);
-      for (int i = gt; i < 32768; i += NGT) { const int row = i >> 7, col = i & 127, ri = col >> 6, n2 = col & 63; float v = 0.f;
-          if (row < 64) { const float rev = (float)((n2 * row) & 63) * (1.0f / 64.0f); v = (ri == 0 ? cos_rev(rev) : sin_rev(rev)) * 0.125f; }
+      for (int i = gt; i < 256 * 512; i += NGT) { const int row = i >> 9, col = i & 511, s = row >> 6, kb = row & 63, sp = col >> 7, ri = (col >> 6) & 1, n2 = col & 63; float v = 0.f;
+          if (s == sp) { const float rev = (float)((n2 * kb) & 63) * (1.0f / 64.0f); v = (ri == 0 ? cos_rev(rev) : sin_rev(rev)) * 0.125f; }
           d[i] = (bf16_t)f2bf(v); } }
 }
 
@@ -473,22 +477,25 @@
         norm_row(src + (size_t)r * 1024, dst + (size_t)r * 1024, g, mv + 1024, mv, lane); }
 }
 
-__device__ __forceinline__ void norm_row_b(const bf16_t* xrow, bf16_t* orow, const float* g, const float* sc, const float* sh, int lane) {
-    f32x4 v[4]; pg8::ld8(xrow + lane * 8, v[0], v[1]); pg8::ld8(xrow + 512 + lane * 8, v[2], v[3]); float s = 0.f;
-#pragma unroll
-    for (int j = 0; j < 4; ++j) s += (v[j].x * v[j].x + v[j].y * v[j].y) + (v[j].z * v[j].z + v[j].w * v[j].w);
-    const float rstd = rsqrtf(wave_sum(s) * (1.0f / 1024.0f) + EPS);
-#pragma unroll
-    for (int hh = 0; hh < 2; ++hh) { const int c = hh * 512 + lane * 8; f32x4 y[2];
-#pragma unroll
-        for (int k = 0; k < 2; ++k) { const f32x4 gg = *(const f32x4*)(g + c + 4 * k), cc = *(const f32x4*)(sc + c + 4 * k), h4 = *(const f32x4*)(sh + c + 4 * k); y[k] = v[2 * hh + k] * rstd * gg * (cc + 1.0f) + h4; }
-        pg8::st8(orow + c, y[0], y[1]); }
-}
 __device__ __forceinline__ void norm_pass_b(const bf16_t* src, int nrows, bf16_t* dst, const float* g, const float* mod, int sh_chunk, int lane, int wave) {
     asm volatile("" : "+v"(lane));
     const int gw = blockIdx.x * NWAVES + wave, NGW = gridDim.x * NWAVES;
-    for (int r = gw; r < nrows; r += NGW) { const float* mv = mod + (r >> 13) * 6144 + sh_chunk * 1024;
-        norm_row_b(src + (size_t)r * 1024, dst + (size_t)r * 1024, g, mv + 1024, mv, lane); }
+#pragma unroll 1
+    for (int b = 0; b < 2; ++b) {
+        const float* mv = mod + b * 6144 + sh_chunk * 1024;
+        f32x4 cg[4], cs[4];
+#pragma unroll
+        for (int j = 0; j < 4; ++j) { const int c = (j >> 1) * 512 + lane * 8 + (j & 1) * 4; const f32x4 gg = *(const f32x4*)(g + c), sc = *(const f32x4*)(mv + 1024 + c); cg[j] = gg * (sc + 1.0f); cs[j] = *(const f32x4*)(mv + c); }
+        for (int r = b * 8192 + gw; r < (b + 1) * 8192 && r < nrows; r += NGW) {
+            const bf16_t* xrow = src + (size_t)r * 1024; bf16_t* orow = dst + (size_t)r * 1024;
+            f32x4 v[4]; pg8::ld8(xrow + lane * 8, v[0], v[1]); pg8::ld8(xrow + 512 + lane * 8, v[2], v[3]); float s = 0.f;
+#pragma unroll
+            for (int j = 0; j < 4; ++j) s += (v[j].x * v[j].x + v[j].y * v[j].y) + (v[j].z * v[j].z + v[j].w * v[j].w);
+            const float rstd = rsqrtf(wave_sum(s) * (1.0f / 1024.0f) + EPS);
+            pg8::st8(orow + lane * 8, v[0] * rstd * cg[0] + cs[0], v[1] * rstd * cg[1] + cs[1]);
+            pg8::st8(orow + 512 + lane * 8, v[2] * rstd * cg[2] + cs[2], v[3] * rstd * cg[3] + cs[3]);
+        }
+    }
 }
 
 __device__ __forceinline__ float sumsq8(u32x4 c) { float s = 0.f;
@@ -497,54 +504,42 @@
 __device__ __forceinline__ u32x4 scale8(u32x4 c, float r, const float* g) { const f32x4 g0 = *(const f32x4*)g, g1 = *(const f32x4*)(g + 4); u32x4 o;
     o.x = pk2(bflo(c.x) * r * g0.x, bfhi(c.x) * r * g0.y); o.y = pk2(bflo(c.y) * r * g0.z, bfhi(c.y) * r * g0.w);
     o.z = pk2(bflo(c.z) * r * g1.x, bfhi(c.z) * r * g1.y); o.w = pk2(bflo(c.w) * r * g1.z, bfhi(c.w) * r * g1.w); return o; }
-__device__ __forceinline__ void prep1_pass(const Args& a, int lane, int wave) {
+__device__ __forceinline__ void conv_pass(const Args& a, int lane, int wave) {
     asm volatile("" : "+v"(lane));
     unsigned char* ws = a.ws;
-    const bf16_t* P = (const bf16_t*)(ws + WS_B); bf16_t* CQN = (bf16_t*)(ws + WS_CQN); bf16_t* CKVN = (bf16_t*)(ws + WS_CKVN); bf16_t* KPE = (bf16_t*)(ws + WS_KPE); bf16_t* MIX = (bf16_t*)(ws + WS_A);
-    const float* qg = a.in[9]; const float* kvg = a.in[10]; const float* cw = a.in[15];
+    const bf16_t* P = (const bf16_t*)(ws + WS_B); bf16_t* MIX = (bf16_t*)(ws + WS_A);
+    const float* cw = a.in[15];
     f32x4 w0[2], w1[2], w2[2];
 #pragma unroll
     for (int i = 0; i < 2; ++i) { w0[i] = *(const f32x4*)(cw + 8 * lane + 4 * i); w1[i] = *(const f32x4*)(cw + 512 + 8 * lane + 4 * i); w2[i] = *(const f32x4*)(cw + 1024 + 8 * lane + 4 * i); }
     const int gw = blockIdx.x * NWAVES + wave, NGW = gridDim.x * NWAVES;
-    for (int r = gw; r < MT; r += NGW) {
-        const bf16_t* pr = P + (size_t)r * NINP;
-        const u32x4 c1 = *(const u32x4*)(pr + lane * 8);
-        u32x4 c2 = (u32x4){0u, 0u, 0u, 0u}; if (lane < 20) c2 = *(const u32x4*)(pr + 512 + lane * 8);
-        const float ss1 = sumsq8(c1), ss2 = sumsq8(c2);
-        const float sq = wave_sum(lane < 48 ? ss1 : 0.f);
-        const float skv = wave_sum((lane >= 48 ? ss1 : 0.f) + (lane < 16 ? ss2 : 0.f));
-        const float rq = rsqrtf(sq * (1.0f / 384.0f) + EPS), rkv = rsqrtf(skv * (1.0f / 256.0f) + EPS);
-        if (lane < 48) *(u32x4*)(CQN + (size_t)r * QR + 8 * lane) = scale8(c1, rq, qg + 8 * lane);
-        else *(u32x4*)(CKVN + (size_t)r * KVR + 8 * (lane - 48)) = scale8(c1, rkv, kvg + 8 * (lane - 48));
-        if (lane < 16) *(u32x4*)(CKVN + (size_t)r * KVR + 128 + 8 * lane) = scale8(c2, rkv, kvg + 128 + 8 * lane);
-        else if (lane < 20) *(u32x4*)(KPE + (size_t)r * 32 + 8 * (lane - 16)) = c2;
-        if (r < ML) {
-            const int t = r & (SEQ - 1);
-            const bf16_t* cb = pr + 672 + 8 * lane;
-            const u32x4 bg = *(const u32x4*)cb, cg0 = *(const u32x4*)(cb + 512), u0 = *(const u32x4*)(cb + 1024);
-            u32x4 cgm = (u32x4){0u, 0u, 0u, 0u}, um = cgm, cgp = cgm, up = cgm;
-            if (t > 0) { cgm = *(const u32x4*)(cb - NINP + 512); um = *(const u32x4*)(cb - NINP + 1024); }
-            if (t < SEQ - 1) { cgp = *(const u32x4*)(cb + NINP + 512); up = *(const u32x4*)(cb + NINP + 1024); }
-            u32x4 o;
-#pragma unroll
-            for (int i = 0; i < 4; ++i) {
-                const float zl_m = bflo(cgm[i]) * bflo(um[i]), zh_m = bfhi(cgm[i]) * bfhi(um[i]);
-                const float zl_0 = bflo(cg0[i]) * bflo(u0[i]), zh_0 = bfhi(cg0[i]) * bfhi(u0[i]);
-                const float zl_p = bflo(cgp[i]) * bflo(up[i]), zh_p = bfhi(cgp[i]) * bfhi(up[i]);
-                const int e = 2 * i;
-                const float yl = zl_m * w0[e >> 2][e & 3] + zl_0 * w1[e >> 2][e & 3] + zl_p * w2[e >> 2][e & 3];
-                const float yh = zh_m * w0[(e + 1) >> 2][(e + 1) & 3] + zh_0 * w1[(e + 1) >> 2][(e + 1) & 3] + zh_p * w2[(e + 1) >> 2][(e + 1) & 3];
-                o[i] = pk2(bflo(bg[i]) * yl, bfhi(bg[i]) * yh);
-            }
-            *(u32x4*)(MIX + (size_t)r * 1024 + 512 + 8 * lane) = o;
+    for (int r = gw; r < ML; r += NGW) {
+        const int t = r & (SEQ - 1);
+        const bf16_t* cb = P + (size_t)r * PLD + 672 + 8 * lane;
+        const u32x4 bg = *(const u32x4*)cb, cg0 = *(const u32x4*)(cb + 512), u0 = *(const u32x4*)(cb + 1024);
+        u32x4 cgm = (u32x4){0u, 0u, 0u, 0u}, um = cgm, cgp = cgm, up = cgm;
+        if (t > 0) { cgm = *(const u32x4*)(cb - PLD + 512); um = *(const u32x4*)(cb - PLD + 1024); }
+        if (t < SEQ - 1) { cgp = *(const u32x4*)(cb + PLD + 512); up = *(const u32x4*)(cb + PLD + 1024); }
+        u32x4 o;
+#pragma unroll
+        for (int i = 0; i < 4; ++i) {
+            const float zl_m = bflo(cgm[i]) * bflo(um[i]), zh_m = bfhi(cgm[i]) * bfhi(um[i]);
+            const float zl_0 = bflo(cg0[i]) * bflo(u0[i]), zh_0 = bfhi(cg0[i]) * bfhi(u0[i]);
+            const float zl_p = bflo(cgp[i]) * bflo(up[i]), zh_p = bfhi(cgp[i]) * bfhi(up[i]);
+            const int e = 2 * i;
+            const float yl = zl_m * w0[e >> 2][e & 3] + zl_0 * w1[e >> 2][e & 3] + zl_p * w2[e >> 2][e & 3];
+            const float yh = zh_m * w0[(e + 1) >> 2][(e + 1) & 3] + zh_0 * w1[(e + 1) >> 2][(e + 1) & 3] + zh_p * w2[(e + 1) >> 2][(e + 1) & 3];
+            o[i] = pk2(bflo(bg[i]) * yl, bfhi(bg[i]) * yh);
         }
+        *(u32x4*)(MIX + (size_t)r * 1024 + 512 + 8 * lane) = o;
     }
 }
 
 __device__ __forceinline__ void prep2_pass(const Args& a, LAS unsigned char* lds, int tid, int lane, int wave) {
     asm volatile("" : "+v"(lane), "+v"(tid));
     unsigned char* ws = a.ws;
-    bf16_t* Q = (bf16_t*)(ws + WS_Q); const bf16_t* KV = (const bf16_t*)(ws + WS_KV); const bf16_t* KPE = (const bf16_t*)(ws + WS_KPE);
+    bf16_t* Q = (bf16_t*)(ws + WS_Q); const bf16_t* KV = (const bf16_t*)(ws + WS_KV); const bf16_t* P = (const bf16_t*)(ws + WS_B);
+    LAS float* rkl = (LAS float*)(lds + 65536);
     bf16_t* Kf = (bf16_t*)(ws + WS_KF); bf16_t* Vt = (bf16_t*)(ws + WS_VT);
     const float* qgain = a.in[13]; const float* kgain = a.in[14];
     const int head = lane >> 3, sub = lane & 7;
@@ -567,20 +562,25 @@
             float cr = 1.f, sr = 0.f, ccol = 1.f, scol = 0.f;
             if (latent) { const int t = r & (SEQ - 1); const float ar = (float)(t >> 6) * inv, ac = (float)(t & 63) * inv;
                 cr = cos_rev(ar - floorf(ar)); sr = sin_rev(ar - floorf(ar)); ccol = cos_rev(ac - floorf(ac)); scol = sin_rev(ac - floorf(ac)); }
-            const bf16_t* kpe = KPE + (size_t)r * 32;
+            const bf16_t* prow = P + (size_t)r * PLD; const bf16_t* kpe = prow + 640;
+            float rq, rkv;
+            { const u32x4 c1 = *(const u32x4*)(prow + lane * 8); u32x4 c2 = (u32x4){0u, 0u, 0u, 0u}; if (lane < 16) c2 = *(const u32x4*)(prow + 512 + lane * 8);
+              const float ss1 = sumsq8(c1), ss2 = sumsq8(c2);
+              const float sq = wave_sum(lane < 48 ? ss1 : 0.f), skv = wave_sum((lane >= 48 ? ss1 : 0.f) + ss2);
+              rq = rsqrtf(sq * (1.0f / 384.0f) + EPS); rkv = rsqrtf(skv * (1.0f / 256.0f) + EPS); if (lane == 0) rkl[kl] = rkv; }
             if (latent) {
                 bf16_t* qp = Q + (size_t)r * 768 + head * 96;
                 const u32x4 nv = *(const u32x4*)(qp + 8 * sub);
                 float pe[4];
 #pragma unroll
-                for (int j = 0; j < 4; ++j) pe[j] = bf1(qp[64 + sub + 8 * j]);
-                float ss = sumsq8(nv) + (pe[0] * pe[0] + pe[1] * pe[1]) + (pe[2] * pe[2] + pe[3] * pe[3]);
+                for (int j = 0; j < 4; ++j) pe[j] = bf1(qp[64 + sub + 8 * j]) * rq;
+                float ss = sumsq8(nv) * (rq * rq) + (pe[0] * pe[0] + pe[1] * pe[1]) + (pe[2] * pe[2] + pe[3] * pe[3]);
                 ss += __shfl_xor(ss, 1); ss += __shfl_xor(ss, 2); ss += __shfl_xor(ss, 4);
-                const float rs = rsqrtf(ss * (1.0f / 96.0f) + EPS);
+                const float rs0 = rsqrtf(ss * (1.0f / 96.0f) + EPS), rs = rs0 * rq;
                 u32x4 o; o.x = pk2(bflo(nv.x) * rs * qgn[0], bfhi(nv.x) * rs * qgn[1]); o.y = pk2(bflo(nv.y) * rs * qgn[2], bfhi(nv.y) * rs * qgn[3]);
                 o.z = pk2(bflo(nv.z) * rs * qgn[4], bfhi(nv.z) * rs * qgn[5]); o.w = pk2(bflo(nv.w) * rs * qgn[6], bfhi(nv.w) * rs * qgn[7]);
                 *(u32x4*)(qp + 8 * sub) = o;
-                const float p0 = pe[0] * rs * qgp[0], p1 = pe[1] * rs * qgp[1], p2 = pe[2] * rs * qgp[2], p3 = pe[3] * rs * qgp[3];
+                const float p0 = pe[0] * rs0 * qgp[0], p1 = pe[1] * rs0 * qgp[1], p2 = pe[2] * rs0 * qgp[2], p3 = pe[3] * rs0 * qgp[3];
                 qp[64 + sub] = (bf16_t)f2bf(p0 * cr - p1 * sr); qp[72 + sub] = (bf16_t)f2bf(p1 * cr + p0 * sr);
                 qp[80 + sub] = (bf16_t)f2bf(p2 * ccol - p3 * scol); qp[88 + sub] = (bf16_t)f2bf(p3 * ccol + p2 * scol);
             }
@@ -589,14 +589,14 @@
                 float pe[4];
 #pragma unroll
                 for (int j = 0; j < 4; ++j) pe[j] = bf1(kpe[sub + 8 * j]);
-                float ss = sumsq8(nv) + (pe[0] * pe[0] + pe[1] * pe[1]) + (pe[2] * pe[2] + pe[3] * pe[3]);
+                float ss = sumsq8(nv) * (rkv * rkv) + (pe[0] * pe[0] + pe[1] * pe[1]) + (pe[2] * pe[2] + pe[3] * pe[3]);
                 ss += __shfl_xor(ss, 1); ss += __shfl_xor(ss, 2); ss += __shfl_xor(ss, 4);
-                const float rs = rsqrtf(ss * (1.0f / 96.0f) + EPS);
+                const float rs0 = rsqrtf(ss * (1.0f / 96.0f) + EPS), rs = rs0 * rkv;
                 bf16_t* kp = Kf + ((size_t)(b * NH + head) * NKEY + key0 + kl) * DQK;
                 u32x4 o; o.x = pk2(bflo(nv.x) * rs * kgn[0], bfhi(nv.x) * rs * kgn[1]); o.y = pk2(bflo(nv.y) * rs * kgn[2], bfhi(nv.y) * rs * kgn[3]);
                 o.z = pk2(bflo(nv.z) * rs * kgn[4], bfhi(nv.z) * rs * kgn[5]); o.w = pk2(bflo(nv.w) * rs * kgn[6], bfhi(nv.w) * rs * kgn[7]);
                 *(u32x4*)(kp + 8 * sub) = o;
-                const float p0 = pe[0] * rs * kgp[0], p1 = pe[1] * rs * kgp[1], p2 = pe[2] * rs * kgp[2], p3 = pe[3] * rs * kgp[3];
+                const float p0 = pe[0] * rs0 * kgp[0], p1 = pe[1] * rs0 * kgp[1], p2 = pe[2] * rs0 * kgp[2], p3 = pe[3] * rs0 * kgp[3];
                 kp[64 + sub] = (bf16_t)f2bf(p0 * cr - p1 * sr); kp[72 + sub] = (bf16_t)f2bf(p1 * cr + p0 * sr);
                 kp[80 + sub] = (bf16_t)f2bf(p2 * ccol - p3 * scol); kp[88 + sub] = (bf16_t)f2bf(p3 * ccol + p2 * scol);
             }
@@ -604,10 +604,10 @@
         __syncthreads();
         { const int h = tid >> 6, d = tid & 63; bf16_t* vp = Vt + ((size_t)(b * NH + h) * 64 + d) * NKEY + key0;
 #pragma unroll
-          for (int i = 0; i < 8; ++i) { unsigned short e[8];
-#pragma unroll
-              for (int k = 0; k < 8; ++k) e[k] = *(const LAS unsigned short*)(lds + (8 * i + k) * 1024 + tid * 2);
-              u32x4 o; o.x = e[0] | ((unsigned)e[1] << 16); o.y = e[2] | ((unsigned)e[3] << 16); o.z = e[4] | ((unsigned)e[5] << 16); o.w = e[6] | ((unsigned)e[7] << 16);
+          for (int i = 0; i < 8; ++i) { float e[8];
+#pragma unroll
+              for (int k = 0; k < 8; ++k) e[k] = bf1(*(const LAS unsigned short*)(lds + (8 * i + k) * 1024 + tid * 2)) * rkl[8 * i + k];
+              u32x4 o; o.x = pk2(e[0], e[1]); o.y = pk2(e[2], e[3]); o.z = pk2(e[4], e[5]); o.w = pk2(e[6], e[7]);
               *(u32x4*)(vp + 8 * i) = o; } }
         __syncthreads();
     }
@@ -668,56 +668,53 @@
         for (int r = 0; r < 16; ++r) { pc0[r] -= m; pc1[r] -= m; }
         f32x16 o0 = {}, o1 = {};
         f32x2 rs2 = (f32x2){0.f, 0.f};
+        f32x16 negm;
+#pragma unroll
+        for (int r = 0; r < 16; ++r) negm[r] = -m;
+        asm volatile("" : "+v"(negm));
         asm volatile("s_waitcnt lgkmcnt(0)\n\ts_barrier" ::: "memory");
-        for (int t = 0; t < NT; ++t) {
-            { const int tk = (t + 4 < NT) ? t + 4 : NT - 1, tv = (t + 3 < NT) ? t + 3 : NT - 1; DMA_K(tk, t & 3); DMA_V(tv, (t + 3) & 3); }
-            const float mx = attn_rowmax(pc0, pc1);
-            if (__builtin_expect(__any(mx > THR), 0)) {
-                const float dl = __builtin_fmaxf(mx, 0.f); m += dl; const float al = __builtin_amdgcn_exp2f(-dl); lsum *= al; rs2 *= al;
-#pragma unroll
-                for (int r = 0; r < 16; ++r) { pc0[r] -= dl; pc1[r] -= dl; o0[r] *= al; o1[r] *= al; }
-            }
-            SBAR();
-            const LAS unsigned char* kn = lds + ((t + 1) & 3) * KSLOT + kro;
-            bf16x8 kfa[6], kfb[6];
-#pragma unroll
-            for (int d0 = 0; d0 < 3; ++d0) { kfa[2 * d0] = *(const LAS bf16x8*)(kn + d0 * 32); kfa[2 * d0 + 1] = *(const LAS bf16x8*)(kn + 32 * 208 + d0 * 32); }
-            SBAR();
-            f32x16 pn0, pn1; const float nm = -m;
-#pragma unroll
-            for (int r = 0; r < 16; ++r) { pn0[r] = nm; pn1[r] = nm; }
-            pn0 = __builtin_amdgcn_mfma_f32_32x32x16_bf16(kfa[0], qf[0], pn0, 0, 0, 0); EXP2(pc0, 0); SBAR();
-#pragma unroll
-            for (int d0 = 3; d0 < 6; ++d0) { kfb[2 * (d0 - 3)] = *(const LAS bf16x8*)(kn + d0 * 32); kfb[2 * (d0 - 3) + 1] = *(const LAS bf16x8*)(kn + 32 * 208 + d0 * 32); }
-            SBAR();
-            pn1 = __builtin_amdgcn_mfma_f32_32x32x16_bf16(kfa[1], qf[0], pn1, 0, 0, 0); EXP2(pc0, 2); SBAR();
-            pn0 = __builtin_amdgcn_mfma_f32_32x32x16_bf16(kfa[2], qf[1], pn0, 0, 0, 0); EXP2(pc0, 4); EXP2(pc0, 6); SBAR();
-            pn1 = __builtin_amdgcn_mfma_f32_32x32x16_bf16(kfa[3], qf[1], pn1, 0, 0, 0); EXP2(pc0, 8); SBAR();
-            pn0 = __builtin_amdgcn_mfma_f32_32x32x16_bf16(kfa[4], qf[2], pn0, 0, 0, 0); EXP2(pc0, 10); EXP2(pc0, 12); SBAR();
-            pn1 = __builtin_amdgcn_mfma_f32_32x32x16_bf16(kfa[5], qf[2], pn1, 0, 0, 0); EXP2(pc0, 14); SBAR();
-            const LAS unsigned char* vb = lds + (t & 3) * VSLOT;
-            bf16x8 va[8];
-#pragma unroll
-            for (int s = 0; s < 4; ++s) { va[2 * s] = *(const LAS bf16x8*)(vb + vro[s]); va[2 * s + 1] = *(const LAS bf16x8*)(vb + vro[s] + 32 * 128); }
-            SBAR();
-            pn0 = __builtin_amdgcn_mfma_f32_32x32x16_bf16(kfb[0], qf[3], pn0, 0, 0, 0); EXP2(pc1, 0); EXP2(pc1, 2); SBAR();
-            pn1 = __builtin_amdgcn_mfma_f32_32x32x16_bf16(kfb[1], qf[3], pn1, 0, 0, 0); EXP2(pc1, 4); SBAR();
-            pn0 = __builtin_amdgcn_mfma_f32_32x32x16_bf16(kfb[2], qf[4], pn0, 0, 0, 0); EXP2(pc1, 6); EXP2(pc1, 8); SBAR();
-            pn1 = __builtin_amdgcn_mfma_f32_32x32x16_bf16(kfb[3], qf[4], pn1, 0, 0, 0); EXP2(pc1, 10); SBAR();
-            pn0 = __builtin_amdgcn_mfma_f32_32x32x16_bf16(kfb[4], qf[5], pn0, 0, 0, 0); EXP2(pc1, 12); SBAR();
-            pn1 = __builtin_amdgcn_mfma_f32_32x32x16_bf16(kfb[5], qf[5], pn1, 0, 0, 0); EXP2(pc1, 14); SBAR();
-            { const bf16x8 pb0 = PKP(pc0, 0);
-              o0 = __builtin_amdgcn_mfma_f32_32x32x16_bf16(va[0], pb0, o0, 0, 0, 0); o1 = __builtin_amdgcn_mfma_f32_32x32x16_bf16(va[1], pb0, o1, 0, 0, 0);
-              const bf16x8 pb1 = PKP(pc0, 8);
-              o0 = __builtin_amdgcn_mfma_f32_32x32x16_bf16(va[2], pb1, o0, 0, 0, 0); o1 = __builtin_amdgcn_mfma_f32_32x32x16_bf16(va[3], pb1, o1, 0, 0, 0);
-              const bf16x8 pb2 = PKP(pc1, 0);
-              o0 = __builtin_amdgcn_mfma_f32_32x32x16_bf16(va[4], pb2, o0, 0, 0, 0); o1 = __builtin_amdgcn_mfma_f32_32x32x16_bf16(va[5], pb2, o1, 0, 0, 0);
-              const bf16x8 pb3 = PKP(pc1, 8);
-              o0 = __builtin_amdgcn_mfma_f32_32x32x16_bf16(va[6], pb3, o0, 0, 0, 0); o1 = __builtin_amdgcn_mfma_f32_32x32x16_bf16(va[7], pb3, o1, 0, 0, 0); }
-            if (k2) asm volatile("s_waitcnt vmcnt(6) lgkmcnt(0)\n\ts_barrier" ::: "memory");
-            else asm volatile("s_waitcnt vmcnt(4) lgkmcnt(0)\n\ts_barrier" ::: "memory");
-            pc0 = pn0; pc1 = pn1;
+#define ATT_ITER(PC0, PC1, PN0, PN1, T) do { \
+            { const int tk_ = ((T) + 4 < NT) ? (T) + 4 : NT - 1, tv_ = ((T) + 3 < NT) ? (T) + 3 : NT - 1; DMA_K(tk_, (T) & 3); DMA_V(tv_, ((T) + 3) & 3); } \
+            const LAS unsigned char* kn = lds + (((T) + 1) & 3) * KSLOT + kro; \
+            bf16x8 kfa[6], kfb[6]; \
+            _Pragma("unroll") for (int d0 = 0; d0 < 3; ++d0) { kfa[2 * d0] = *(const LAS bf16x8*)(kn + d0 * 32); kfa[2 * d0 + 1] = *(const LAS bf16x8*)(kn + 32 * 208 + d0 * 32); } \
+            SBAR(); \
+            PN0 = __builtin_amdgcn_mfma_f32_32x32x16_bf16(kfa[0], qf[0], negm, 0, 0, 0); EXP2(PC0, 0); SBAR(); \
+            _Pragma("unroll") for (int d0 = 3; d0 < 6; ++d0) { kfb[2 * (d0 - 3)] = *(const LAS bf16x8*)(kn + d0 * 32); kfb[2 * (d0 - 3) + 1] = *(const LAS bf16x8*)(kn + 32 * 208 + d0 * 32); } \
+            SBAR(); \
+            PN1 = __builtin_amdgcn_mfma_f32_32x32x16_bf16(kfa[1], qf[0], negm, 0, 0, 0); EXP2(PC0, 2); SBAR(); \
+            PN0 = __builtin_amdgcn_mfma_f32_32x32x16_bf16(kfa[2], qf[1], PN0, 0, 0, 0); EXP2(PC0, 4); EXP2(PC0, 6); SBAR(); \
+            PN1 = __builtin_amdgcn_mfma_f32_32x32x16_bf16(kfa[3], qf[1], PN1, 0, 0, 0); EXP2(PC0, 8); SBAR(); \
+            PN0 = __builtin_amdgcn_mfma_f32_32x32x16_bf16(kfa[4], qf[2], PN0, 0, 0, 0); EXP2(PC0, 10); EXP2(PC0, 12); SBAR(); \
+            PN1 = __builtin_amdgcn_mfma_f32_32x32x16_bf16(kfa[5], qf[2], PN1, 0, 0, 0); EXP2(PC0, 14); SBAR(); \
+            const LAS unsigned char* vb = lds + ((T) & 3) * VSLOT; \
+            bf16x8 va[8]; \
+            _Pragma("unroll") for (int s = 0; s < 4; ++s) { va[2 * s] = *(const LAS bf16x8*)(vb + vro[s]); va[2 * s + 1] = *(const LAS bf16x8*)(vb + vro[s] + 32 * 128); } \
+            SBAR(); \
+            PN0 = __builtin_amdgcn_mfma_f32_32x32x16_bf16(kfb[0], qf[3], PN0, 0, 0, 0); EXP2(PC1, 0); EXP2(PC1, 2); SBAR(); \
+            PN1 = __builtin_amdgcn_mfma_f32_32x32x16_bf16(kfb[1], qf[3], PN1, 0, 0, 0); EXP2(PC1, 4); SBAR(); \
+            PN0 = __builtin_amdgcn_mfma_f32_32x32x16_bf16(kfb[2], qf[4], PN0, 0, 0, 0); EXP2(PC1, 6); EXP2(PC1, 8); SBAR(); \
+            PN1 = __builtin_amdgcn_mfma_f32_32x32x16_bf16(kfb[3], qf[4], PN1, 0, 0, 0); EXP2(PC1, 10); SBAR(); \
+            PN0 = __builtin_amdgcn_mfma_f32_32x32x16_bf16(kfb[4], qf[5], PN0, 0, 0, 0); EXP2(PC1, 12); SBAR(); \
+            PN1 = __builtin_amdgcn_mfma_f32_32x32x16_bf16(kfb[5], qf[5], PN1, 0, 0, 0); EXP2(PC1, 14); SBAR(); \
+            { const bf16x8 pb0 = PKP(PC0, 0); \
+              o0 = __builtin_amdgcn_mfma_f32_32x32x16_bf16(va[0], pb0, o0, 0, 0, 0); o1 = __builtin_amdgcn_mfma_f32_32x32x16_bf16(va[1], pb0, o1, 0, 0, 0); \
+              const bf16x8 pb1 = PKP(PC0, 8); \
+              o0 = __builtin_amdgcn_mfma_f32_32x32x16_bf16(va[2], pb1, o0, 0, 0, 0); o1 = __builtin_amdgcn_mfma_f32_32x32x16_bf16(va[3], pb1, o1, 0, 0, 0); \
+              const bf16x8 pb2 = PKP(PC1, 0); \
+              o0 = __builtin_amdgcn_mfma_f32_32x32x16_bf16(va[4], pb2, o0, 0, 0, 0); o1 = __builtin_amdgcn_mfma_f32_32x32x16_bf16(va[5], pb2, o1, 0, 0, 0); \
+              const bf16x8 pb3 = PKP(PC1, 8); \
+              o0 = __builtin_amdgcn_mfma_f32_32x32x16_bf16(va[6], pb3, o0, 0, 0, 0); o1 = __builtin_amdgcn_mfma_f32_32x32x16_bf16(va[7], pb3, o1, 0, 0, 0); } \
+            if (k2) asm volatile("s_waitcnt vmcnt(6) lgkmcnt(0)\n\ts_barrier" ::: "memory"); \
+            else asm volatile("s_waitcnt vmcnt(4) lgkmcnt(0)\n\ts_barrier" ::: "memory"); \
+        } while (0)
+        f32x16 pd0, pd1;
+        static_assert(NT % 2 == 0, "two tiles per loop trip");
+        for (int t = 0; t < NT; t += 2) {
+            ATT_ITER(pc0, pc1, pd0, pd1, t);
+            ATT_ITER(pd0, pd1, pc0, pc1, t + 1);
         }
+#undef ATT_ITER
         lsum += rs2.x + rs2.y;
         const float lt = lsum + __shfl_xor(lsum, 32); const float il = 1.0f / lt;
         bf16_t* op = MIX + qrow * 1024 + h * 64 + 4 * hi;
@@ -743,9 +740,9 @@
     unsigned* barw = (unsigned*)a.ws;
     volatile LAS unsigned* bst = (volatile LAS unsigned*)(lds_raw + 131072 + 64);
     if (threadIdx.x < 2) bst[threadIdx.x] = 0u;
-    if (blockIdx.x == 0) for (int i = threadIdx.x; i < XCD_BAR_WORDS; i += NTHR) barw[i] = 0u;
     __syncthreads();
-    XcdBarrier xbar; xbar.bar = barw; xbar.x = 0; xbar.st = bst;
+    XcdBarrier xbar = xcd_barrier_post(barw, bst);
+    if (a.out == nullptr) grid.sync();
 #define GSYNC() do { for (int s_ = 0; s_ < PROBE_SYNC; ++s_) xcd_barrier(xbar); } while (0)
     const int tid = threadIdx.x, lane = tid & 63, wave = __builtin_amdgcn_readfirstlane(tid >> 6);
     const int G = gridDim.x, cu = blockIdx.x;
@@ -755,25 +752,23 @@
     bf16_t* XB = (bf16_t*)(ws + WS_XB);
 
     p0_prologue(a, lds, tid, lane, wave);
-    grid.sync();
-    xbar = xcd_barrier_post(barw, bst);
+    GSYNC();
     norm_pass(a.in[0], ML, XN, a.in[6], mod, 0, -1, lane, wave);
     norm_pass(a.in[2], MC, XN + (size_t)ML * 1024, a.in[6], mod, 0, 2, lane, wave);
     GSYNC();
     { pg8::ProbStd p = pg8::make_std(XN, 1024, ws + WS_WIN, 1024, 1024); pg8::StaticOrder S; S.init(MT, NINP, G, cu);
-      pg8::EpiBf16 E{(bf16_t*)(ws + WS_B), NINP}; pg8::gemm_phase<pg8::EpiBf16, pg8::ProbStd, true>(lds, p, S, E); }
+      pg8::EpiBf16 E{(bf16_t*)(ws + WS_B), PLD, NIN}; pg8::gemm_phase<pg8::EpiBf16, pg8::ProbStd, true>(lds, p, S, E); }
     { pg8::ProbWc p{(const char*)(ws + WS_WF), (const char*)(ws + WS_D256), 256, 1024 * 2, 256 * 2, (size_t)128 * 1024 * 2, (size_t)128 * 256 * 2};
       pg8::StaticOrder S; S.init(2048, 1024, G, (cu + 32) & 255);
-      pg8::EpiBf16 E{(bf16_t*)(ws + WS_WC), 1024}; pg8::gemm_phase<pg8::EpiBf16, pg8::ProbWc, true>(lds, p, S, E); }
+      pg8::EpiBf16 E{(bf16_t*)(ws + WS_WC), 1024, 1 << 30}; pg8::gemm_phase<pg8::EpiBf16, pg8::ProbWc, true>(lds, p, S, E); }
     GSYNC();
-    prep1_pass(a, lane, wave);
-    GSYNC();
-    { pg8::ProbStd p = pg8::make_std(ws + WS_CQN, QR, ws + WS_WUQ, QR, QR); pg8::StaticOrder S; S.init(ML, 768, G, cu);
-      pg8::EpiBf16 E{(bf16_t*)(ws + WS_Q), 768}; pg8::gemm_phase<pg8::EpiBf16, pg8::ProbStd, true>(lds, p, S, E); }
-    { pg8::ProbStd p = pg8::make_std(ws + WS_CKVN, KVR, ws + WS_WUKV, KVR, KVR); pg8::StaticOrder S; S.init(MT, 1024, G, (cu + 64) & 255);
-      pg8::EpiBf16 E{(bf16_t*)(ws + WS_KV), 1024}; pg8::gemm_phase<pg8::EpiBf16, pg8::ProbStd, true>(lds, p, S, E); }
+    { pg8::ProbStd p = pg8::make_std(ws + WS_B, PLD, ws + WS_WUQ, QR, QR); pg8::StaticOrder S; S.init(ML, 768, G, cu);
+      pg8::EpiBf16 E{(bf16_t*)(ws + WS_Q), 768, 1 << 30}; pg8::gemm_phase<pg8::EpiBf16, pg8::ProbStd, true>(lds, p, S, E); }
+    { pg8::ProbStd p = pg8::make_std(ws + WS_B + QR * 2, PLD, ws + WS_WUKV, KVR, KVR); pg8::StaticOrder S; S.init(MT, 1024, G, (cu + 64) & 255);
+      pg8::EpiBf16 E{(bf16_t*)(ws + WS_KV), 1024, 1 << 30}; pg8::gemm_phase<pg8::EpiBf16, pg8::ProbStd, true>(lds, p, S, E); }
     GSYNC();
     prep2_pass(a, lds, tid, lane, wave);
+    conv_pass(a, lane, wave);
     GSYNC();
     for (int p_ = 0; p_ < PROBE_ATTN; ++p_) attn_phase(a, lds, tid, lane, wave);
     GSYNC();
@@ -793,8 +788,8 @@
             { pg8::ProbStd p = pg8::make_std(ws + WS_W1D, 256, ws + WS_Z1, 256, 256); pg8::StaticOrder S; S.init(256, 131072, G, cu);
               pg8::EpiG2 E{(bf16_t*)(ws + WS_G2)}; pg8::gemm_phase<pg8::EpiG2, pg8::ProbStd, true>(lds, p, S, E); }
             GSYNC();
-            { pg8::ProbG3 p{(const char*)(ws + WS_W2D), (const char*)(ws + WS_G2), 128, 128 * 2, 128 * 128 * 2, (size_t)128 * 128 * 2, (size_t)128 * 128 * 128 * 2};
-              pg8::StaticOrder S; S.init(256, 262144, G, cu);
+            { pg8::ProbG3 p{(const char*)(ws + WS_W2D), (const char*)(ws + WS_G2), 512, 512 * 2, 128 * 128 * 2, (size_t)128 * 512 * 2, (size_t)128 * 128 * 128 * 2};
+              pg8::StaticOrder S; S.init(256, 65536, G, cu);
               pg8::EpiG3 E{XB, modl + 2 * 1024, 6144}; pg8::gemm_phase<pg8::EpiG3, pg8::ProbG3, true>(lds, p, S, E); }
             GSYNC();
         }
@@ -827,6 +822,7 @@
     Args a{};
     for (int i = 0; i < 21; ++i) a.in[i] = (const float*)d_in[i];
     a.out = (float*)d_out; a.ws = (unsigned char*)d_ws;
+    (void)hipMemsetAsync(d_ws, 0, 16384, stream);
     void* args[] = {&a};
     hipError_t e = hipLaunchCooperativeKernel((const void*)fwd_kernel, dim3(grid), dim3(NTHR), args, LDS_BYTES, stream);
     if (e != hipSuccess) fprintf(stderr, "cooperative launch failed: %s\n", hipGetErrorString(e));
```

Result: faster. 1.327 ms (-5.8%).
